# Optimization experiments

Measured on AMD Instinct MI355X. Metric: run time of the kernel, lower is better.

## Reference

```python
"""Hybrid decoder trunk: DEPTH post-norm (DeepNorm) layers, each with
  (1) a parallel-head-group token mixer: one combined input projection whose columns are
      partitioned between a causal Conformer convolution group and a chunked gated linear
      attention (GLA) group; group outputs are concatenated and passed through one output
      projection,
  (2) 4-head cross-attention into 256 fixed memory tokens,
  (3) a dense SwiGLU FFN.
Each sub-layer: x <- LayerNorm(alpha * x + f(x)), alpha = (2*DEPTH)^(1/4).
Inputs: x (BATCH, SEQ, D_MODEL), mem (BATCH, 256, D_MODEL), per-layer weights stacked on a
leading DEPTH axis. Output: (BATCH, SEQ, D_MODEL).
"""
import math
import jax, jax.numpy as jnp
from jax import lax
import numpy as np

D_MODEL = 1024
BATCH = 4
SEQ = 8192
DEPTH = 4

D_MIX = D_MODEL
CONV_DIM = D_MIX // 2
CONV_WIDTH = 31
GLA_HEADS = 4
GLA_VAL_DIM = D_MIX // 2
GLA_HEAD_V = GLA_VAL_DIM // GLA_HEADS
GLA_KEY_DIM = GLA_VAL_DIM // 2
GLA_HEAD_K = GLA_KEY_DIM // GLA_HEADS
GATE_RANK = 16
GATE_TAU = 16.0
GLA_CHUNK = 64
IN_COLS = 2 * CONV_DIM + 2 * GLA_KEY_DIM + 2 * GLA_VAL_DIM + GATE_RANK
MEM_LEN = 256
X_HEADS = 4
X_HEAD_DIM = D_MODEL // X_HEADS
D_FF = int(math.ceil(8 * D_MODEL / 3 / 256) * 256)
DEEPNORM_ALPHA = (2 * DEPTH) ** 0.25
DEEPNORM_BETA = (8 * DEPTH) ** -0.25
LN_EPS = 1e-5


def layer_norm(x, g, b):
    xf = x.astype(jnp.float32)
    mu = jnp.mean(xf, axis=-1, keepdims=True)
    xc = xf - mu
    var = jnp.mean(xc * xc, axis=-1, keepdims=True)
    return (xc * lax.rsqrt(var + LN_EPS) * g.astype(jnp.float32) + b.astype(jnp.float32)).astype(x.dtype)


def rms_norm(x, g):
    xf = x.astype(jnp.float32)
    ms = jnp.mean(xf * xf, axis=-1, keepdims=True)
    return (xf * lax.rsqrt(ms + LN_EPS) * g.astype(jnp.float32)).astype(x.dtype)


def causal_depthwise_conv(u, w, b):
    c = u.shape[-1]
    y = lax.conv_general_dilated(
        u, w[:, None, :].astype(u.dtype), window_strides=(1,),
        padding=[(w.shape[0] - 1, 0)],
        dimension_numbers=("NWC", "WIO", "NWC"),
        feature_group_count=c)
    return y + b


def gla_chunked(q, k, v, log_a):
    """Causal gated linear attention, chunkwise form.
    q, k, log_a: (B, T, H, dk); v: (B, T, H, dv). Recurrence per head:
      S_t = diag(a_t) S_{t-1} + k_t^T v_t,  o_t = q_t S_t."""
    out_dtype = v.dtype
    bsz, t, h, dk = q.shape
    dv = v.shape[-1]
    n = t // GLA_CHUNK

    def to_chunks(z):
        return z.astype(jnp.float32).reshape(bsz, n, GLA_CHUNK, h, z.shape[-1]).transpose(0, 3, 1, 2, 4)

    qc = to_chunks(q) * (dk ** -0.5)
    kc, vc, gc = to_chunks(k), to_chunks(v), to_chunks(log_a)
    bcum = jnp.cumsum(gc, axis=3)
    b_last = bcum[:, :, :, -1:, :]
    qe = qc * jnp.exp(bcum)
    ke = kc * jnp.exp(-bcum)
    kd = kc * jnp.exp(b_last - bcum)
    causal = jnp.tril(jnp.ones((GLA_CHUNK, GLA_CHUNK), dtype=bool))
    att = jnp.einsum("bhncd,bhnsd->bhncs", qe, ke)
    att = jnp.where(causal, att, 0.0)
    o_intra = jnp.einsum("bhncs,bhnse->bhnce", att, vc)
    upd = jnp.einsum("bhncd,bhnce->bhnde", kd, vc)
    decay = jnp.exp(b_last[:, :, :, 0, :])

    def step(state, inp):
        dec, u = inp
        return dec[..., None] * state + u, state

    s0 = jnp.zeros((bsz, h, dk, dv), jnp.float32)
    _, s_prev = lax.scan(step, s0, (jnp.moveaxis(decay, 2, 0), jnp.moveaxis(upd, 2, 0)))
    s_prev = jnp.moveaxis(s_prev, 0, 2)
    o_inter = jnp.einsum("bhncd,bhnde->bhnce", qe, s_prev)
    o = (o_intra + o_inter).transpose(0, 2, 3, 1, 4).reshape(bsz, t, h, dv)
    return o.astype(out_dtype)


def hybrid_mixer(h, w_in, w_a2, b_a, conv_w, conv_b, conv_ln_g, conv_ln_b, gla_norm_g, w_out):
    bsz, t, _ = h.shape
    proj = h @ w_in
    cuts = np.cumsum([CONV_DIM, CONV_DIM, GLA_KEY_DIM, GLA_KEY_DIM, GLA_VAL_DIM, GLA_VAL_DIM]).tolist()
    c_a, c_g, q, k, v, r, a_low = jnp.split(proj, cuts, axis=-1)
    u = c_a * jax.nn.sigmoid(c_g)
    u = causal_depthwise_conv(u, conv_w, conv_b)
    u = jax.nn.silu(layer_norm(u, conv_ln_g, conv_ln_b))
    z = a_low @ w_a2 + b_a
    log_a = jax.nn.log_sigmoid(z.astype(jnp.float32)) / GATE_TAU
    heads = lambda y, d: y.reshape(bsz, t, GLA_HEADS, d)
    o = gla_chunked(heads(q, GLA_HEAD_K), heads(k, GLA_HEAD_K), heads(v, GLA_HEAD_V),
                    heads(log_a, GLA_HEAD_K))
    o = rms_norm(o, gla_norm_g) * jax.nn.silu(heads(r, GLA_HEAD_V))
    o = o.reshape(bsz, t, GLA_VAL_DIM)
    return jnp.concatenate([u, o], axis=-1) @ w_out


def memory_cross_attention(x, mem, w_q, w_kv, w_o):
    bsz, t, _ = x.shape
    q = (x @ w_q).reshape(bsz, t, X_HEADS, X_HEAD_DIM)
    kv = mem @ w_kv
    k, v = jnp.split(kv, 2, axis=-1)
    k = k.reshape(bsz, MEM_LEN, X_HEADS, X_HEAD_DIM)
    v = v.reshape(bsz, MEM_LEN, X_HEADS, X_HEAD_DIM)
    s = jnp.einsum("bthd,bmhd->bhtm", q.astype(jnp.float32), k.astype(jnp.float32)) * (X_HEAD_DIM ** -0.5)
    p = jax.nn.softmax(s, axis=-1).astype(v.dtype)
    o = jnp.einsum("bhtm,bmhd->bthd", p, v).reshape(bsz, t, D_MODEL)
    return o @ w_o


def swiglu(x, w_in, w_out):
    g, u = jnp.split(x @ w_in, 2, axis=-1)
    return (jax.nn.silu(g) * u) @ w_out


def setup_inputs(seed: int = 0) -> dict:
    key = jax.random.key(seed)
    ks = jax.random.split(key, 24)
    nrm = lambda k, shape, scale: jax.random.normal(k, shape, jnp.float32) * scale
    gain = lambda k, shape: 1.0 + nrm(k, shape, 0.02)
    L = DEPTH
    return {
        "x": nrm(ks[0], (BATCH, SEQ, D_MODEL), 1.0),
        "mem": nrm(ks[1], (BATCH, MEM_LEN, D_MODEL), 1.0),
        "ln0_g": gain(ks[2], (D_MODEL,)),
        "ln0_b": nrm(ks[3], (D_MODEL,), 0.02),
        "w_in": nrm(ks[4], (L, D_MODEL, IN_COLS), D_MODEL ** -0.5),
        "w_a2": nrm(ks[5], (L, GATE_RANK, GLA_KEY_DIM), GATE_RANK ** -0.5),
        "b_a": nrm(ks[6], (L, GLA_KEY_DIM), 0.01),
        "conv_w": nrm(ks[7], (L, CONV_WIDTH, CONV_DIM), CONV_WIDTH ** -0.5),
        "conv_b": nrm(ks[8], (L, CONV_DIM), 0.02),
        "conv_ln_g": gain(ks[9], (L, CONV_DIM)),
        "conv_ln_b": nrm(ks[10], (L, CONV_DIM), 0.02),
        "gla_norm_g": gain(ks[11], (L, GLA_HEAD_V)),
        "w_mix_out": nrm(ks[12], (L, D_MIX, D_MODEL), DEEPNORM_BETA * D_MIX ** -0.5),
        "ln1_g": gain(ks[13], (L, D_MODEL)),
        "ln1_b": nrm(ks[14], (L, D_MODEL), 0.02),
        "w_xq": nrm(ks[15], (L, D_MODEL, D_MODEL), D_MODEL ** -0.5),
        "w_xkv": jnp.concatenate([
            nrm(ks[16], (L, D_MODEL, D_MODEL), D_MODEL ** -0.5),
            nrm(jax.random.fold_in(ks[16], 1), (L, D_MODEL, D_MODEL), DEEPNORM_BETA * D_MODEL ** -0.5)], axis=-1),
        "w_xo": nrm(ks[17], (L, D_MODEL, D_MODEL), DEEPNORM_BETA * D_MODEL ** -0.5),
        "ln2_g": gain(ks[18], (L, D_MODEL)),
        "ln2_b": nrm(ks[19], (L, D_MODEL), 0.02),
        "w_ffn_in": nrm(ks[20], (L, D_MODEL, 2 * D_FF), D_MODEL ** -0.5),
        "w_ffn_out": nrm(ks[21], (L, D_FF, D_MODEL), DEEPNORM_BETA * D_FF ** -0.5),
        "ln3_g": gain(ks[22], (L, D_MODEL)),
        "ln3_b": nrm(ks[23], (L, D_MODEL), 0.02),
    }


def reference(x, mem, ln0_g, ln0_b, w_in, w_a2, b_a, conv_w, conv_b, conv_ln_g, conv_ln_b,
              gla_norm_g, w_mix_out, ln1_g, ln1_b, w_xq, w_xkv, w_xo, ln2_g, ln2_b,
              w_ffn_in, w_ffn_out, ln3_g, ln3_b):
    h = layer_norm(x, ln0_g, ln0_b)
    for l in range(DEPTH):
        mix = hybrid_mixer(h, w_in[l], w_a2[l], b_a[l], conv_w[l], conv_b[l], conv_ln_g[l],
                           conv_ln_b[l], gla_norm_g[l], w_mix_out[l])
        h = layer_norm(DEEPNORM_ALPHA * h + mix, ln1_g[l], ln1_b[l])
        xa = memory_cross_attention(h, mem, w_xq[l], w_xkv[l], w_xo[l])
        h = layer_norm(DEEPNORM_ALPHA * h + xa, ln2_g[l], ln2_b[l])
        ff = swiglu(h, w_ffn_in[l], w_ffn_out[l])
        h = layer_norm(DEEPNORM_ALPHA * h + ff, ln3_g[l], ln3_b[l])
    return h
```

## Files before the change

kernel.hip:

```cpp
#include <hip/hip_runtime.h>
#include <hip/hip_cooperative_groups.h>
#include <cstdio>
#include <cstdint>

typedef unsigned short bf16_t;
typedef unsigned u32x4 __attribute__((ext_vector_type(4)));
typedef float f32x4 __attribute__((ext_vector_type(4)));

constexpr int D = 1024, BATCH = 4, SEQ = 8192, DEPTH = 4, M = BATCH * SEQ;
constexpr int IN_COLS = 2576, PROJ_LD = 2560, MEM_LEN = 256, D_FF = 2816;
constexpr int C_CA = 0, C_CG = 512, C_Q = 1024, C_K = 1280, C_V = 1536, C_R = 2048, C_AL = 2560;
constexpr float LN_EPS = 1e-5f;
constexpr float ALPHA = 1.681792830507429f;

constexpr size_t MiB = 1u << 20;
constexpr size_t WS_CTL = 0;
constexpr size_t WS_K = 8 * MiB;
constexpr size_t WS_VT = 16 * MiB;
constexpr size_t WS_MEMB = 24 * MiB;
constexpr size_t WS_MEMP = 26 * MiB;
constexpr size_t WS_ALOW = 28 * MiB;
constexpr size_t WS_DEC = 29 * MiB;
constexpr size_t WS_CNT = 0;
constexpr size_t WS_BAR = 65536;
constexpr size_t WS_CSP = 1 * MiB;
constexpr size_t WS_CS = 6 * MiB;
constexpr size_t WS_SLOTS = 30 * MiB;
constexpr size_t WS_MUR = 31 * MiB;
constexpr size_t WS_WT = 32 * MiB;
constexpr size_t WS_HB = 160 * MiB;
constexpr size_t WS_PROJ = 224 * MiB;
constexpr size_t WS_Q = 224 * MiB;
constexpr size_t WS_ACT = 224 * MiB;
constexpr size_t WS_UPD = 384 * MiB;
constexpr size_t WS_MIXIN = 448 * MiB;
constexpr size_t WS_END = 512 * MiB;

__host__ __device__ __forceinline__ int key_of_slot(int p) { const int e = p & 7, kg = (p >> 3) & 3; return (p & ~31) + 16 * (e >> 2) + 4 * kg + (e & 3); }
__host__ __device__ __forceinline__ int slot_of_key(int k) { const int w = k & 31; return (k & ~31) + 8 * ((w >> 2) & 3) + 4 * (w >> 4) + (w & 3); }

__device__ __forceinline__ float bf2f(bf16_t b) { return __uint_as_float(((unsigned)b) << 16); }
__device__ __forceinline__ bf16_t f2bf(float f) { unsigned u = __float_as_uint(f); return (bf16_t)((u + 0x7fffu + ((u >> 16) & 1u)) >> 16); }
__device__ __forceinline__ float ldf(const float* p) { return *p; }
__device__ __forceinline__ float ldf(const bf16_t* p) { return bf2f(*p); }
__device__ __forceinline__ float sigmoidf_(float x) { return 1.f / (1.f + __expf(-x)); }
__device__ __forceinline__ float siluf_(float x) { return x / (1.f + __expf(-x)); }
__device__ __forceinline__ float wave_sum(float v) {
#pragma unroll
    for (int o = 1; o < 64; o <<= 1) v += __shfl_xor(v, o);
    return v;
}
__device__ __forceinline__ float wave_max(float v) {
#pragma unroll
    for (int o = 1; o < 64; o <<= 1) v = fmaxf(v, __shfl_xor(v, o));
    return v;
}

namespace pg8 {
#define PG8_LAS __attribute__((address_space(3)))
typedef unsigned short bf16_t;
typedef short bf16x8 __attribute__((ext_vector_type(8)));
typedef float f32x4 __attribute__((ext_vector_type(4)));
typedef unsigned u32x4 __attribute__((ext_vector_type(4)));
constexpr int BM = 256, BK = 64, HALF = 128, HTB = HALF * BK * 2  , STAGE_BYTES = 8 * HTB, NXCD = 8, WGM = 8;

__host__ __device__ __forceinline__ int lds_byte(int r, int c) { const int st = (r >> 4) * 2 + (c >> 5), rr = r & 15, cc = c & 31, ob = rr * 64 + cc * 2; return st * 1024 + (ob ^ (((ob >> 9) & 1) << 5)); }
__host__ __device__ __forceinline__ void stage_rc(int b, int& R, int& C) { const int st = b / 1024, sb = b % 1024, swz = sb ^ (((sb >> 9) & 1) << 5); R = (st >> 1) * 16 + swz / 64; C = (st & 1) * 32 + (swz % 64) / 2; }
__host__ __device__ __forceinline__ int perm32(int rho) { const int n = rho >> 4, i = rho & 15; return 8 * (i >> 2) + 4 * n + (i & 3); }

struct Unit { int pm, pn; };
struct Gemm { const bf16_t* A; const bf16_t* Bt; int M, N, K; };

struct StaticOrder {
    int nM, nN, nwg, G, c;
    __host__ __device__ void init(int M, int N, int G_, int c_) { nM = M / BM; nN = N / BM; nwg = nM * nN; G = G_; c = c_; }
    __host__ __device__ bool next(int i, Unit& u) const {
        const long L = (long)i * G + c; if (L >= nwg) return false;
        int wgid = (int)L; { const int q = nwg / NXCD, r = nwg % NXCD, xcd = wgid % NXCD, off = wgid / NXCD; wgid = (xcd < r ? xcd * (q + 1) : r * (q + 1) + (xcd - r) * q) + off; }
        const int nig = WGM * nN, gid = wgid / nig, fm = gid * WGM, gsz = (nM - fm) < WGM ? (nM - fm) : WGM;
        u.pm = fm + ((wgid % nig) % gsz); u.pn = (wgid % nig) / gsz; return true;
    }
    __device__ __forceinline__ void a_ready(const Unit&) const {}
    __device__ __forceinline__ void done(const Unit&) const {}
};


template <int MM, int NN> struct StaticOrderT {
    static constexpr int nM = MM / BM, nN = NN / BM, nwg = nM * nN;
    int G, c;
    __host__ __device__ void init(int G_, int c_) { G = G_; c = c_; }
    __host__ __device__ bool next(int i, Unit& u) const {
        const long L = (long)i * G + c; if (L >= nwg) return false;
        int wgid = (int)L; { constexpr int q = nwg / NXCD, r = nwg % NXCD; const int xcd = wgid % NXCD, off = wgid / NXCD; wgid = (xcd < r ? xcd * (q + 1) : r * (q + 1) + (xcd - r) * q) + off; }
        constexpr int nig = WGM * nN; const int gid = wgid / nig, fm = gid * WGM, gsz = (nM - fm) < WGM ? (nM - fm) : WGM;
        u.pm = fm + ((wgid % nig) % gsz); u.pn = (wgid % nig) / gsz; return true;
    }
    __device__ __forceinline__ void a_ready(const Unit&) const {}
    __device__ __forceinline__ void done(const Unit&) const {}
};
typedef float f32x2 __attribute__((ext_vector_type(2)));
__device__ __forceinline__ unsigned cvt_pk_bf16(float lo, float hi) { unsigned r; asm volatile("v_cvt_pk_bf16_f32 %0, %1, %2" : "=v"(r) : "v"(lo), "v"(hi)); return r; }
__device__ __forceinline__ u32x4 pack8(const f32x4 v0, const f32x4 v1) { u32x4 w; w.x = cvt_pk_bf16(v0[0], v0[1]); w.y = cvt_pk_bf16(v0[2], v0[3]); w.z = cvt_pk_bf16(v1[0], v1[1]); w.w = cvt_pk_bf16(v1[2], v1[3]); return w; }
__device__ __forceinline__ float silu_fast(float x) { return x * __builtin_amdgcn_rcpf(1.f + __expf(-x)); }
struct EpiBf16 {
    static constexpr bool PERM = true, AFTER_DRAIN = false;
    bf16_t* O; int ldc;
    __device__ __forceinline__ void operator()(const f32x4 (&acc)[2][2][4][2], const Unit& u, int wr, int wc, int fr, int fq) const {
        const int row0 = u.pm * BM + wr * 64 + fr, col0 = u.pn * BM + wc * 32 + 8 * fq;
#pragma unroll
        for (int ai = 0; ai < 2; ++ai)
#pragma unroll
            for (int m = 0; m < 4; ++m) { bf16_t* rowp = O + (size_t)(row0 + ai * HALF + m * 16) * ldc + col0;
#pragma unroll
                for (int bj = 0; bj < 2; ++bj) *(u32x4*)(rowp + bj * HALF) = pack8(acc[ai][bj][m][0], acc[ai][bj][m][1]); }
    }
};
struct EpiProj {
    static constexpr bool PERM = true, AFTER_DRAIN = false;
    bf16_t* O; bf16_t* AL;
    __device__ __forceinline__ void operator()(const f32x4 (&acc)[2][2][4][2], const Unit& u, int wr, int wc, int fr, int fq) const {
        const int row0 = u.pm * BM + wr * 64 + fr, col0 = u.pn * BM + wc * 32 + 8 * fq;
        if (u.pn < 10) {
#pragma unroll
            for (int ai = 0; ai < 2; ++ai)
#pragma unroll
                for (int m = 0; m < 4; ++m) { bf16_t* rowp = O + (size_t)(row0 + ai * HALF + m * 16) * 2560 + col0;
#pragma unroll
                    for (int bj = 0; bj < 2; ++bj) *(u32x4*)(rowp + bj * HALF) = pack8(acc[ai][bj][m][0], acc[ai][bj][m][1]); }
        } else if (wc == 0 && fq < 2) {
#pragma unroll
            for (int ai = 0; ai < 2; ++ai)
#pragma unroll
                for (int m = 0; m < 4; ++m) *(u32x4*)(AL + (size_t)(row0 + ai * HALF + m * 16) * 16 + 8 * fq) = pack8(acc[ai][0][m][0], acc[ai][0][m][1]);
        }
    }
};
struct EpiRes {
    static constexpr bool PERM = false, AFTER_DRAIN = false;
    float* HF; float alpha; static constexpr int ldc = 1024;
    __device__ __forceinline__ void operator()(const f32x4 (&acc)[2][2][4][2], const Unit& u, int wr, int wc, int fr, int fq) const {
        const int row0 = u.pm * BM + wr * 64 + fr, col0 = u.pn * BM + wc * 32 + 4 * fq;
#pragma unroll
        for (int ai = 0; ai < 2; ++ai)
#pragma unroll
            for (int m = 0; m < 4; ++m) { float* rowp = HF + (size_t)(row0 + ai * HALF + m * 16) * ldc + col0;
#pragma unroll
                for (int bj = 0; bj < 2; ++bj)
#pragma unroll
                    for (int n = 0; n < 2; ++n) { f32x4* p = (f32x4*)(rowp + bj * HALF + n * 16); const f32x4 h = *p; *p = h * alpha + acc[ai][bj][m][n]; } }
    }
};
struct EpiSwiglu {
    static constexpr bool PERM = true, AFTER_DRAIN = false;
    bf16_t* O; static constexpr int ldc = 2816;
    __device__ __forceinline__ void operator()(const f32x4 (&acc)[2][2][4][2], const Unit& u, int wr, int wc, int fr, int fq) const {
        const int row0 = u.pm * BM + wr * 64 + fr, col0 = u.pn * HALF + wc * 32 + 8 * fq;
#pragma unroll
        for (int ai = 0; ai < 2; ++ai)
#pragma unroll
            for (int m = 0; m < 4; ++m) { f32x4 a0, a1;
#pragma unroll
                for (int j = 0; j < 4; ++j) { a0[j] = silu_fast(acc[ai][0][m][0][j]) * acc[ai][1][m][0][j]; a1[j] = silu_fast(acc[ai][0][m][1][j]) * acc[ai][1][m][1][j]; }
                *(u32x4*)(O + (size_t)(row0 + ai * HALF + m * 16) * ldc + col0) = pack8(a0, a1); }
    }
};

__device__ __forceinline__ void row_stats8(const float* MUR, int row0, float (&mu)[2][4], float (&rs)[2][4]) {
#pragma unroll
    for (int ai = 0; ai < 2; ++ai)
#pragma unroll
        for (int m = 0; m < 4; ++m) { const f32x2 t = *(const f32x2*)(MUR + 2 * (size_t)(row0 + ai * HALF + m * 16)); mu[ai][m] = t.x; rs[ai][m] = t.y; }
}
struct EpiBf16LN {
    static constexpr bool PERM = true, AFTER_DRAIN = false;
    bf16_t* O; int ldc; const float* MUR; const float* cs; const float* cb;
    __device__ __forceinline__ void operator()(const f32x4 (&acc)[2][2][4][2], const Unit& u, int wr, int wc, int fr, int fq) const {
        const int row0 = u.pm * BM + wr * 64 + fr, col0 = u.pn * BM + wc * 32 + 8 * fq;
        float mu[2][4], rs[2][4]; row_stats8(MUR, row0, mu, rs);
#pragma unroll
        for (int bj = 0; bj < 2; ++bj) { const f32x4 s0 = *(const f32x4*)(cs + col0 + bj * HALF), s1 = *(const f32x4*)(cs + col0 + bj * HALF + 4), b0 = *(const f32x4*)(cb + col0 + bj * HALF), b1 = *(const f32x4*)(cb + col0 + bj * HALF + 4);
#pragma unroll
            for (int ai = 0; ai < 2; ++ai)
#pragma unroll
                for (int m = 0; m < 4; ++m) { const f32x4 v0 = (acc[ai][bj][m][0] - s0 * mu[ai][m]) * rs[ai][m] + b0, v1 = (acc[ai][bj][m][1] - s1 * mu[ai][m]) * rs[ai][m] + b1;
                    *(u32x4*)(O + (size_t)(row0 + ai * HALF + m * 16) * ldc + col0 + bj * HALF) = pack8(v0, v1); } }
    }
};
struct EpiProjLN {
    static constexpr bool PERM = true, AFTER_DRAIN = false;
    bf16_t* O; bf16_t* AL; const float* MUR; const float* cs; const float* cb;
    __device__ __forceinline__ void operator()(const f32x4 (&acc)[2][2][4][2], const Unit& u, int wr, int wc, int fr, int fq) const {
        const int row0 = u.pm * BM + wr * 64 + fr, col0 = u.pn * BM + wc * 32 + 8 * fq;
        float mu[2][4], rs[2][4]; row_stats8(MUR, row0, mu, rs);
        if (u.pn < 10) {
#pragma unroll
            for (int bj = 0; bj < 2; ++bj) { const f32x4 s0 = *(const f32x4*)(cs + col0 + bj * HALF), s1 = *(const f32x4*)(cs + col0 + bj * HALF + 4), b0 = *(const f32x4*)(cb + col0 + bj * HALF), b1 = *(const f32x4*)(cb + col0 + bj * HALF + 4);
#pragma unroll
                for (int ai = 0; ai < 2; ++ai)
#pragma unroll
                    for (int m = 0; m < 4; ++m) { const f32x4 v0 = (acc[ai][bj][m][0] - s0 * mu[ai][m]) * rs[ai][m] + b0, v1 = (acc[ai][bj][m][1] - s1 * mu[ai][m]) * rs[ai][m] + b1;
                        *(u32x4*)(O + (size_t)(row0 + ai * HALF + m * 16) * 2560 + col0 + bj * HALF) = pack8(v0, v1); } }
        } else if (wc == 0 && fq < 2) {
            const f32x4 s0 = *(const f32x4*)(cs + col0), s1 = *(const f32x4*)(cs + col0 + 4), b0 = *(const f32x4*)(cb + col0), b1 = *(const f32x4*)(cb + col0 + 4);
#pragma unroll
            for (int ai = 0; ai < 2; ++ai)
#pragma unroll
                for (int m = 0; m < 4; ++m) { const f32x4 v0 = (acc[ai][0][m][0] - s0 * mu[ai][m]) * rs[ai][m] + b0, v1 = (acc[ai][0][m][1] - s1 * mu[ai][m]) * rs[ai][m] + b1;
                    *(u32x4*)(AL + (size_t)(row0 + ai * HALF + m * 16) * 16 + 8 * fq) = pack8(v0, v1); }
        }
    }
};
struct EpiSwigluLN {
    static constexpr bool PERM = true, AFTER_DRAIN = false;
    bf16_t* O; const float* MUR; const float* cs; const float* cb; static constexpr int ldc = 2816;
    __device__ __forceinline__ void operator()(const f32x4 (&acc)[2][2][4][2], const Unit& u, int wr, int wc, int fr, int fq) const {
        const int row0 = u.pm * BM + wr * 64 + fr, wrow = u.pn * BM + wc * 32 + 8 * fq, col0 = u.pn * HALF + wc * 32 + 8 * fq;
        float mu[2][4], rs[2][4]; row_stats8(MUR, row0, mu, rs);
        const f32x4 sg0 = *(const f32x4*)(cs + wrow), sg1 = *(const f32x4*)(cs + wrow + 4), bg0 = *(const f32x4*)(cb + wrow), bg1 = *(const f32x4*)(cb + wrow + 4);
        const f32x4 su0 = *(const f32x4*)(cs + wrow + HALF), su1 = *(const f32x4*)(cs + wrow + HALF + 4), bu0 = *(const f32x4*)(cb + wrow + HALF), bu1 = *(const f32x4*)(cb + wrow + HALF + 4);
#pragma unroll
        for (int ai = 0; ai < 2; ++ai)
#pragma unroll
            for (int m = 0; m < 4; ++m) {
                const f32x4 g0 = (acc[ai][0][m][0] - sg0 * mu[ai][m]) * rs[ai][m] + bg0, g1 = (acc[ai][0][m][1] - sg1 * mu[ai][m]) * rs[ai][m] + bg1;
                const f32x4 u0 = (acc[ai][1][m][0] - su0 * mu[ai][m]) * rs[ai][m] + bu0, u1 = (acc[ai][1][m][1] - su1 * mu[ai][m]) * rs[ai][m] + bu1;
                f32x4 a0, a1;
#pragma unroll
                for (int j = 0; j < 4; ++j) { a0[j] = silu_fast(g0[j]) * u0[j]; a1[j] = silu_fast(g1[j]) * u1[j]; }
                *(u32x4*)(O + (size_t)(row0 + ai * HALF + m * 16) * ldc + col0) = pack8(a0, a1); }
    }
};
struct EpiResLN {
    static constexpr bool PERM = false, AFTER_DRAIN = false;
    const float* Xin; float* Yout; bf16_t* YB; float* MUR; const float* gp; const float* bp; unsigned long long* slots; unsigned* cnt; float alpha; PG8_LAS unsigned char* lds;
    __device__ __forceinline__ void operator()(f32x4 (&acc)[2][2][4][2], const Unit& u, int wr, int wc, int fr, int fq) const {
        typedef unsigned u32x2 __attribute__((ext_vector_type(2)));
        const int row0 = u.pm * BM + wr * 64 + fr, col0 = u.pn * BM + wc * 32 + 4 * fq;
        float mu[2][4], rs[2][4]; row_stats8(MUR, row0, mu, rs);
#pragma unroll
        for (int bj = 0; bj < 2; ++bj)
#pragma unroll
            for (int n = 0; n < 2; ++n) { const f32x4 g4 = *(const f32x4*)(gp + col0 + bj * HALF + n * 16), b4 = *(const f32x4*)(bp + col0 + bj * HALF + n * 16);
#pragma unroll
                for (int ai = 0; ai < 2; ++ai)
#pragma unroll
                    for (int m = 0; m < 4; ++m) { const size_t off = (size_t)(row0 + ai * HALF + m * 16) * 1024 + col0 + bj * HALF + n * 16;
                        f32x4 yo;
                        if (Xin) yo = *(const f32x4*)(Xin + off);
                        else { const u32x2 t = *(const u32x2*)(YB + off); yo = (f32x4){__uint_as_float(t.x << 16), __uint_as_float(t.x & 0xffff0000u), __uint_as_float(t.y << 16), __uint_as_float(t.y & 0xffff0000u)}; }
                        const f32x4 yn = ((yo - mu[ai][m]) * rs[ai][m] * g4 + b4) * alpha + acc[ai][bj][m][n];
                        acc[ai][bj][m][n] = yn; if (Yout) *(f32x4*)(Yout + off) = yn;
                        u32x2 w; w.x = cvt_pk_bf16(yn[0], yn[1]); w.y = cvt_pk_bf16(yn[2], yn[3]); *(u32x2*)(YB + off) = w; } }
        PG8_LAS f32x2* P = (PG8_LAS f32x2*)(lds + 131072);
#pragma unroll
        for (int ai = 0; ai < 2; ++ai)
#pragma unroll
            for (int m = 0; m < 4; ++m) {
                float s = 0.f;
#pragma unroll
                for (int bj = 0; bj < 2; ++bj)
#pragma unroll
                    for (int n = 0; n < 2; ++n) { const f32x4 x = acc[ai][bj][m][n]; s += (x[0] + x[1]) + (x[2] + x[3]); }
                s += __shfl_xor(s, 16); s += __shfl_xor(s, 32);
                const float mw = s * (1.0f / 64.0f); float q = 0.f;
#pragma unroll
                for (int bj = 0; bj < 2; ++bj)
#pragma unroll
                    for (int n = 0; n < 2; ++n) { const f32x4 d = acc[ai][bj][m][n] - mw; q += (d[0] * d[0] + d[1] * d[1]) + (d[2] * d[2] + d[3] * d[3]); }
                q += __shfl_xor(q, 16); q += __shfl_xor(q, 32);
                if (fq == 0) P[(ai * HALF + wr * 64 + m * 16 + fr) * 4 + wc] = (f32x2){mw, q};
            }
        asm volatile("s_waitcnt lgkmcnt(0)" ::: "memory"); __builtin_amdgcn_s_barrier(); asm volatile("" ::: "memory");
        const int wid = wr * 4 + wc, lane = fq * 16 + fr, row = wid * 32 + (lane & 31);
        if (lane < 32) {
            const f32x2 a = P[row * 4 + 0], b = P[row * 4 + 1], c = P[row * 4 + 2], d = P[row * 4 + 3];
            const float mt = (a.x + b.x + c.x + d.x) * 0.25f;
            const float da = a.x - mt, db = b.x - mt, dc = c.x - mt, dd = d.x - mt;
            const float m2 = (a.y + b.y) + (c.y + d.y) + 64.0f * ((da * da + db * db) + (dc * dc + dd * dd));
            __hip_atomic_store(slots + ((size_t)(u.pm * BM + row) * 4 + u.pn), ((unsigned long long)__float_as_uint(m2) << 32) | __float_as_uint(mt), __ATOMIC_RELAXED, __HIP_MEMORY_SCOPE_AGENT);
        }
        asm volatile("s_waitcnt vmcnt(0)" ::: "memory");
        unsigned old = 0u;
        if (lane == 0) old = __hip_atomic_fetch_add(cnt + u.pm, 1u, __ATOMIC_RELAXED, __HIP_MEMORY_SCOPE_AGENT);
        old = (unsigned)__builtin_amdgcn_readfirstlane((int)old);
        if (old == 31u) {
#pragma unroll
            for (int rr = 0; rr < 4; ++rr) { const int r = lane * 4 + rr; const unsigned long long* sl = slots + (size_t)(u.pm * BM + r) * 4; float mt[4], m2[4], ms = 0.f;
#pragma unroll
                for (int t = 0; t < 4; ++t) { const unsigned long long w = __hip_atomic_load(sl + t, __ATOMIC_RELAXED, __HIP_MEMORY_SCOPE_AGENT); mt[t] = __uint_as_float((unsigned)w); m2[t] = __uint_as_float((unsigned)(w >> 32)); ms += mt[t]; }
                const float mean = ms * 0.25f; float q = 0.f;
#pragma unroll
                for (int t = 0; t < 4; ++t) { const float dm = mt[t] - mean; q += m2[t] + 256.0f * dm * dm; }
                *(f32x2*)(MUR + 2 * (size_t)(u.pm * BM + r)) = (f32x2){mean, 1.0f / sqrtf(q * (1.0f / 1024.0f) + 1e-5f)}; }
        }
    }
};

template <class Epi, class Sched, bool ALIGN_EPI, bool SP2, int KC>
__device__ __forceinline__ void gemm_phase(PG8_LAS unsigned char* lds, const Gemm g, const Sched& S, const Epi& E, const int tid) {
    const int wid = __builtin_amdgcn_readfirstlane(tid >> 6), lane = tid & 63, wr = wid >> 2, wc = wid & 3, fr = lane & 15, fq = lane >> 4;
    constexpr int K = KC, nt = K / BK;
    unsigned voffA[2], voffB[2];
#pragma unroll
    for (int i = 0; i < 2; ++i) { int R, C; stage_rc(tid * 16 + i * 8192, R, C); const int Rb = Epi::PERM ? ((R & ~31) + perm32(R & 31)) : R;
        voffA[i] = (unsigned)(R * K + C) * 2u; voffB[i] = (unsigned)(Rb * K + C) * 2u; }
    const size_t kstep = (size_t)(BK * 2);
    const size_t hstep = (size_t)HALF * K * 2;
    const size_t tstep = 2 * hstep;
    const unsigned ldsw = (unsigned)wid * 1024u;
    const int aoff = lds_byte(wr * 64 + fr, fq * 8), boff = lds_byte(wc * 32 + fr, fq * 8);
#define PG8_SA(b, h) (((b) * 2 + (h)) * HTB)
#define PG8_SB(b, h) ((4 + (b) * 2 + (h)) * HTB)
#define PG8_STAGE(bufoff, gbase, voff) do { _Pragma("unroll") for (int _i = 0; _i < 2; ++_i) \
        __builtin_amdgcn_global_load_lds((const unsigned*)((const char*)(gbase) + (voff)[_i]), (PG8_LAS unsigned*)(lds + (bufoff) + ldsw + _i * 8192), 16, 0, 0); } while (0)
#define PG8_LDA(dst, b, h) do { _Pragma("unroll") for (int m = 0; m < 4; ++m) _Pragma("unroll") for (int k = 0; k < 2; ++k) dst[m][k] = *(const PG8_LAS bf16x8*)(lds + PG8_SA(b, h) + aoff + m * 2048 + k * 1024); } while (0)
#define PG8_LDB(dst, b, h) do { _Pragma("unroll") for (int n = 0; n < 2; ++n) _Pragma("unroll") for (int k = 0; k < 2; ++k) dst[n][k] = *(const PG8_LAS bf16x8*)(lds + PG8_SB(b, h) + boff + n * 2048 + k * 1024); } while (0)
#define PG8_MMA(ai, bj, At, Bt) do { __builtin_amdgcn_s_setprio(1); _Pragma("unroll") for (int m = 0; m < 4; ++m) _Pragma("unroll") for (int n = 0; n < 2; ++n) _Pragma("unroll") for (int k = 0; k < 2; ++k) \
        acc[ai][bj][m][n] = __builtin_amdgcn_mfma_f32_16x16x32_bf16(Bt[n][k], At[m][k], acc[ai][bj][m][n], 0, 0, 0); __builtin_amdgcn_s_setprio(0); } while (0)
#define PG8_WAIT_V(n) asm volatile("s_waitcnt vmcnt(" #n ")" ::: "memory")
#define PG8_WAIT_L(n) asm volatile("s_waitcnt lgkmcnt(" #n ")" ::: "memory")
#define PG8_BAR __builtin_amdgcn_s_barrier()
#define PG8_SCHED __builtin_amdgcn_sched_barrier(0)
    Unit cur, nxt; int ui = 0;
    if (!S.next(0, cur)) return;
    f32x4 acc[2][2][4][2];
#pragma unroll
    for (int a = 0; a < 2; ++a)
#pragma unroll
        for (int b = 0; b < 2; ++b)
#pragma unroll
            for (int m = 0; m < 4; ++m)
#pragma unroll
                for (int n = 0; n < 2; ++n) acc[a][b][m][n] = (f32x4){0.f, 0.f, 0.f, 0.f};
    bf16x8 At[4][2], B0[2][2], B1[2][2];
    const char* cA = (const char*)g.A + (size_t)cur.pm * tstep; const char* cB = (const char*)g.Bt + (size_t)cur.pn * tstep;
    S.a_ready(cur);
    if constexpr (SP2) {
        PG8_STAGE(PG8_SB(0, 0), cB, voffB); PG8_STAGE(PG8_SB(0, 1), cB + hstep, voffB); PG8_STAGE(PG8_SA(0, 0), cA, voffA); PG8_STAGE(PG8_SA(0, 1), cA + hstep, voffA);
        if (wr == 1) PG8_BAR;
        PG8_WAIT_V(2); PG8_BAR;
        PG8_STAGE(PG8_SB(1, 0), cB + kstep, voffB); PG8_STAGE(PG8_SA(1, 0), cA + kstep, voffA); PG8_STAGE(PG8_SB(1, 1), cB + hstep + kstep, voffB);
        PG8_WAIT_V(6); PG8_BAR;
    } else {
        PG8_STAGE(PG8_SB(0, 0), cB, voffB); PG8_STAGE(PG8_SA(0, 0), cA, voffA); PG8_STAGE(PG8_SB(0, 1), cB + hstep, voffB); PG8_STAGE(PG8_SA(0, 1), cA + hstep, voffA);
        if (wr == 1) PG8_BAR;
        PG8_WAIT_V(4); PG8_BAR;
        PG8_STAGE(PG8_SB(1, 0), cB + kstep, voffB); PG8_STAGE(PG8_SA(1, 0), cA + kstep, voffA); PG8_STAGE(PG8_SB(1, 1), cB + hstep + kstep, voffB);
        PG8_WAIT_V(6); PG8_BAR;
    }
    for (;;) {
        const bool has_next = S.next(ui + 1, nxt);
        const char* nA = has_next ? (const char*)g.A + (size_t)nxt.pm * tstep : cA; const char* nB = has_next ? (const char*)g.Bt + (size_t)nxt.pn * tstep : cB;
        for (int t = 0; t < nt; t += 2) {
            const bool last = (t == nt - 2);
            const char* a1 = cA + (size_t)(t + 1) * kstep;
            const char* a2 = last ? nA : cA + (size_t)(t + 2) * kstep; const char* b2 = last ? nB : cB + (size_t)(t + 2) * kstep;
            const char* a3 = a2 + kstep; const char* b3 = b2 + kstep;
            if (last && has_next) S.a_ready(nxt);
            if constexpr (SP2) {
            PG8_LDB(B0, 0, 0); PG8_LDB(B1, 0, 1); PG8_SCHED; PG8_LDA(At, 0, 0); PG8_STAGE(PG8_SA(1, 1), a1 + hstep, voffA);
            PG8_WAIT_V(8); PG8_WAIT_L(0); PG8_BAR; PG8_MMA(0, 0, At, B0); PG8_MMA(0, 1, At, B1); PG8_BAR; PG8_SCHED;
            PG8_LDA(At, 0, 1); PG8_STAGE(PG8_SB(0, 0), b2, voffB); PG8_STAGE(PG8_SB(0, 1), b2 + hstep, voffB); PG8_STAGE(PG8_SA(0, 0), a2, voffA);
            PG8_WAIT_V(8); PG8_WAIT_L(0); PG8_BAR; PG8_MMA(1, 0, At, B0); PG8_MMA(1, 1, At, B1); PG8_BAR; PG8_SCHED;
            PG8_LDB(B0, 1, 0); PG8_LDB(B1, 1, 1); PG8_SCHED; PG8_LDA(At, 1, 0); PG8_STAGE(PG8_SA(0, 1), a2 + hstep, voffA);
            PG8_WAIT_V(8); PG8_WAIT_L(0); PG8_BAR; PG8_MMA(0, 0, At, B0); PG8_MMA(0, 1, At, B1); PG8_BAR; PG8_SCHED;
            PG8_LDA(At, 1, 1); PG8_STAGE(PG8_SB(1, 0), b3, voffB); PG8_STAGE(PG8_SB(1, 1), b3 + hstep, voffB); PG8_STAGE(PG8_SA(1, 0), a3, voffA);
            PG8_WAIT_V(8); PG8_WAIT_L(0); PG8_BAR; PG8_MMA(1, 0, At, B0); PG8_MMA(1, 1, At, B1); PG8_BAR; PG8_SCHED;
            } else {
            PG8_LDB(B0, 0, 0); PG8_SCHED; PG8_LDA(At, 0, 0); PG8_STAGE(PG8_SA(1, 1), a1 + hstep, voffA);
            PG8_WAIT_L(8); PG8_BAR; PG8_WAIT_L(0); PG8_MMA(0, 0, At, B0); PG8_BAR; PG8_SCHED;
            PG8_LDB(B1, 0, 1); PG8_STAGE(PG8_SB(0, 0), b2, voffB);
            PG8_BAR; PG8_WAIT_L(0); PG8_MMA(0, 1, At, B1); PG8_BAR;
            PG8_LDA(At, 0, 1); PG8_STAGE(PG8_SA(0, 0), a2, voffA);
            PG8_BAR; PG8_WAIT_L(0); PG8_MMA(1, 0, At, B0); PG8_BAR; PG8_SCHED;
            PG8_STAGE(PG8_SB(0, 1), b2 + hstep, voffB);
            PG8_WAIT_V(6); PG8_BAR; PG8_MMA(1, 1, At, B1); PG8_BAR;
            PG8_LDB(B0, 1, 0); PG8_SCHED; PG8_LDA(At, 1, 0); PG8_STAGE(PG8_SA(0, 1), a2 + hstep, voffA);
            PG8_WAIT_L(8); PG8_BAR; PG8_WAIT_L(0); PG8_MMA(0, 0, At, B0); PG8_BAR; PG8_SCHED;
            PG8_LDB(B1, 1, 1); PG8_STAGE(PG8_SB(1, 0), b3, voffB);
            PG8_BAR; PG8_WAIT_L(0); PG8_MMA(0, 1, At, B1); PG8_BAR;
            PG8_LDA(At, 1, 1); PG8_STAGE(PG8_SA(1, 0), a3, voffA);
            PG8_BAR; PG8_WAIT_L(0); PG8_MMA(1, 0, At, B0); PG8_BAR; PG8_SCHED;
            PG8_STAGE(PG8_SB(1, 1), b3 + hstep, voffB);
            PG8_WAIT_V(6); PG8_BAR; PG8_MMA(1, 1, At, B1); PG8_BAR;
            }
        }
        if constexpr (ALIGN_EPI) { if (wr == 0) PG8_BAR; }
        if constexpr (!Epi::AFTER_DRAIN) { E(acc, cur, wr, wc, fr, fq); S.done(cur); }
        if (!has_next) break;
#pragma unroll
        for (int a = 0; a < 2; ++a)
#pragma unroll
            for (int b = 0; b < 2; ++b)
#pragma unroll
                for (int m = 0; m < 4; ++m)
#pragma unroll
                    for (int n = 0; n < 2; ++n) acc[a][b][m][n] = (f32x4){0.f, 0.f, 0.f, 0.f};
        cur = nxt; cA = nA; cB = nB; ++ui;
        if constexpr (ALIGN_EPI) { if (wr == 1) PG8_BAR; }
    }
    PG8_WAIT_V(0);
    if constexpr (!ALIGN_EPI) { if (wr == 0) PG8_BAR; }
    PG8_BAR;
    if constexpr (Epi::AFTER_DRAIN) { E.fused(acc, cur, wr, wc, fr, fq, lds, wid, lane); S.done(cur); }
#undef PG8_SA
#undef PG8_SB
#undef PG8_STAGE
#undef PG8_LDA
#undef PG8_LDB
#undef PG8_MMA
#undef PG8_WAIT_V
#undef PG8_WAIT_L
#undef PG8_BAR
#undef PG8_SCHED
}
}
namespace cg = cooperative_groups;
#define LAS __attribute__((address_space(3)))
#define LDS_WAIT() asm volatile("s_waitcnt lgkmcnt(0)" ::: "memory")
constexpr int NWAVES = 8, LDS_BYTES = 147456;
constexpr size_t WT_XK = 0, WT_XV = (size_t)4096 * 1024, WT_L0 = (size_t)2 * 4096 * 1024, WT_LSTRIDE = 14680064;
constexpr size_t WO_IN = 0, WO_MIX = 2883584, WO_XQ = WO_MIX + 1048576, WO_XO = WO_XQ + 1048576, WO_FF1 = WO_XO + 1048576, WO_FF2 = WO_FF1 + 5767168;
static_assert(WO_FF2 + 2883584 == WT_LSTRIDE && (WT_L0 + 4 * WT_LSTRIDE) * 2 == 128 * MiB, "weight map");
constexpr int I_IN = 16 * 81, I_SQ = 512, I_XKV = 1024, I_FF1 = 16 * 176, I_FF2 = 44 * 32, I_LAYER = I_IN + 3 * I_SQ + I_XKV + I_FF1 + I_FF2;

struct Args { const float* in[24]; float* out; unsigned char* ws; int ph_lo, ph_hi, sub, pad; };

__device__ __forceinline__ unsigned pk2(float lo, float hi) { return (unsigned)f2bf(lo) | ((unsigned)f2bf(hi) << 16); }
__device__ __forceinline__ void cvt_item(const float* W, int K, int N, int k0, int n0, bf16_t* dst, LAS float* scr, int lane) {
#pragma unroll
    for (int i = 0; i < 32; ++i) { const int kk = 2 * i + (lane >> 5), n = n0 + (lane & 31); scr[kk * 33 + (lane & 31)] = n < N ? W[(size_t)(k0 + kk) * N + n] : 0.f; }
    LDS_WAIT(); asm volatile("" ::: "memory");
    const int c = lane & 7;
#pragma unroll
    for (int j = 0; j < 4; ++j) { const int n = (lane >> 3) + 8 * j; const LAS float* s = scr + (8 * c) * 33 + n;
        u32x4 o; o.x = pk2(s[0 * 33], s[1 * 33]); o.y = pk2(s[2 * 33], s[3 * 33]); o.z = pk2(s[4 * 33], s[5 * 33]); o.w = pk2(s[6 * 33], s[7 * 33]);
        *(u32x4*)(dst + (size_t)n * K + k0 + 8 * c) = o; }
    LDS_WAIT(); asm volatile("" ::: "memory");
}
__device__ __forceinline__ void ln_row(const float* in, float* outf, bf16_t* outb, const float* g, const float* b, int lane) {
    const f32x4* xr = (const f32x4*)in + lane;
    f32x4 v[4]; float s = 0.f;
#pragma unroll
    for (int j = 0; j < 4; ++j) { v[j] = xr[64 * j]; s += (v[j].x + v[j].y) + (v[j].z + v[j].w); }
    const float mean = wave_sum(s) * (1.f / D); float s2 = 0.f;
#pragma unroll
    for (int j = 0; j < 4; ++j) { v[j] = v[j] - mean; s2 += (v[j].x * v[j].x + v[j].y * v[j].y) + (v[j].z * v[j].z + v[j].w * v[j].w); }
    const float rstd = rsqrtf(wave_sum(s2) * (1.f / D) + LN_EPS);
#pragma unroll
    for (int j = 0; j < 4; ++j) {
        const int c = (64 * j + lane) * 4;
        const f32x4 o = v[j] * rstd * *(const f32x4*)(g + c) + *(const f32x4*)(b + c);
        *((f32x4*)outf + 64 * j + lane) = o;
        *(unsigned long long*)(outb + c) = (unsigned long long)pk2(o.x, o.y) | ((unsigned long long)pk2(o.z, o.w) << 32);
    }
}


__device__ __forceinline__ void cvt_item_ln(const float* W, int K, int N, int k0, int n0, bf16_t* dst, LAS float* scr, int lane, const float* g, const float* b, float* csp, float* cbp) {
    float cs = 0.f, cb = 0.f;
#pragma unroll
    for (int i = 0; i < 32; ++i) { const int kk = 2 * i + (lane >> 5), n = n0 + (lane & 31); const float w = n < N ? W[(size_t)(k0 + kk) * N + n] : 0.f; const float wg = w * g[k0 + kk];
        scr[kk * 33 + (lane & 31)] = wg; cs += bf2f(f2bf(wg)); cb += b[k0 + kk] * w; }
    cs += __shfl_xor(cs, 32); cb += __shfl_xor(cb, 32);
    if (lane < 32) { csp[lane] = cs; cbp[lane] = cb; }
    LDS_WAIT(); asm volatile("" ::: "memory");
    const int c = lane & 7;
#pragma unroll
    for (int j = 0; j < 4; ++j) { const int n = (lane >> 3) + 8 * j; const LAS float* s = scr + (8 * c) * 33 + n;
        u32x4 o; o.x = pk2(s[0 * 33], s[1 * 33]); o.y = pk2(s[2 * 33], s[3 * 33]); o.z = pk2(s[4 * 33], s[5 * 33]); o.w = pk2(s[6 * 33], s[7 * 33]);
        *(u32x4*)(dst + (size_t)n * K + k0 + 8 * c) = o; }
    LDS_WAIT(); asm volatile("" ::: "memory");
}
__device__ __forceinline__ void x_row(const float* in, bf16_t* outb, float* mur, int lane) {
    const f32x4* xr = (const f32x4*)in + lane;
    f32x4 v[4]; float s = 0.f;
#pragma unroll
    for (int j = 0; j < 4; ++j) { v[j] = xr[64 * j]; s += (v[j].x + v[j].y) + (v[j].z + v[j].w);
        *(unsigned long long*)(outb + (64 * j + lane) * 4) = (unsigned long long)pk2(v[j].x, v[j].y) | ((unsigned long long)pk2(v[j].z, v[j].w) << 32); }
    const float mean = wave_sum(s) * (1.f / D); float s2 = 0.f;
#pragma unroll
    for (int j = 0; j < 4; ++j) { const f32x4 d = v[j] - mean; s2 += (d.x * d.x + d.y * d.y) + (d.z * d.z + d.w * d.w); }
    const float rstd = rsqrtf(wave_sum(s2) * (1.f / D) + LN_EPS);
    if (lane == 0) { mur[0] = mean; mur[1] = rstd; }
}
__device__ __forceinline__ void ln_row_f32(float* io, const float* g, const float* b, int lane) {
    f32x4* xr = (f32x4*)io + lane;
    f32x4 v[4]; float s = 0.f;
#pragma unroll
    for (int j = 0; j < 4; ++j) { v[j] = xr[64 * j]; s += (v[j].x + v[j].y) + (v[j].z + v[j].w); }
    const float mean = wave_sum(s) * (1.f / D); float s2 = 0.f;
#pragma unroll
    for (int j = 0; j < 4; ++j) { v[j] = v[j] - mean; s2 += (v[j].x * v[j].x + v[j].y * v[j].y) + (v[j].z * v[j].z + v[j].w * v[j].w); }
    const float rstd = rsqrtf(wave_sum(s2) * (1.f / D) + LN_EPS);
#pragma unroll
    for (int j = 0; j < 4; ++j) { const int c = (64 * j + lane) * 4; xr[64 * j] = v[j] * rstd * *(const f32x4*)(g + c) + *(const f32x4*)(b + c); }
}

__device__ __forceinline__ void alow_rows(const bf16_t* YB, const bf16_t* Wal, const float* MUR, const float* cs, const float* cb, bf16_t* ALOW, int gw, int NGW, int lane) {
    typedef short bf16x8_t __attribute__((ext_vector_type(8)));
    typedef unsigned u32x2_t __attribute__((ext_vector_type(2)));
    const int i = lane & 15, kg = lane >> 4;
    for (int rb = gw; rb < M / 16; rb += NGW) {
        const bf16_t* ap = YB + (size_t)(rb * 16 + i) * 1024 + 8 * kg; const bf16_t* wp = Wal + (size_t)i * 1024 + 8 * kg;
        f32x4 acc0 = (f32x4){0.f, 0.f, 0.f, 0.f}, acc1 = acc0;
#pragma unroll
        for (int s0 = 0; s0 < 32; s0 += 8) { bf16x8_t af[8], wf[8];
#pragma unroll
            for (int s = 0; s < 8; ++s) { af[s] = *(const bf16x8_t*)(ap + 32 * (s0 + s)); wf[s] = *(const bf16x8_t*)(wp + 32 * (s0 + s)); }
#pragma unroll
            for (int s = 0; s < 8; s += 2) { acc0 = __builtin_amdgcn_mfma_f32_16x16x32_bf16(wf[s], af[s], acc0, 0, 0, 0); acc1 = __builtin_amdgcn_mfma_f32_16x16x32_bf16(wf[s + 1], af[s + 1], acc1, 0, 0, 0); } }
        const float mu = MUR[2 * (size_t)(rb * 16 + i)], rs = MUR[2 * (size_t)(rb * 16 + i) + 1];
        const f32x4 c4 = *(const f32x4*)(cs + 4 * kg), b4 = *(const f32x4*)(cb + 4 * kg);
        const f32x4 z = ((acc0 + acc1) - c4 * mu) * rs + b4;
        u32x2_t w; w.x = pk2(z[0], z[1]); w.y = pk2(z[2], z[3]);
        *(u32x2_t*)(ALOW + (size_t)(rb * 16 + i) * 16 + 4 * kg) = w;
    }
}
#define XB_TMO      128
#define XB_XCNT(j)  (256  + 64 * (j))
#define XB_XSUB(j)  (1280 + 64 * (j))
#define XB_XGEN(j)  (2304 + 64 * (j))
#define XB_TOP      3328
#define XB_TOPGEN   3392
#define XCD_BAR_WORDS 3456
#define XB_SPIN_CAP (1u << 18)

__device__ __forceinline__ unsigned xb_ld(unsigned* p)              { return __hip_atomic_load(p, __ATOMIC_RELAXED, __HIP_MEMORY_SCOPE_AGENT); }
__device__ __forceinline__ unsigned xb_add(unsigned* p, unsigned v) { return __hip_atomic_fetch_add(p, v, __ATOMIC_RELAXED, __HIP_MEMORY_SCOPE_AGENT); }
__device__ __forceinline__ unsigned xb_xcc_id() { return (unsigned)__builtin_amdgcn_s_getreg((3 << 11) | 20) & 0xFu; }
#define XB_SPIN(cond, bar) do { unsigned _sp = 0; while (cond) { __builtin_amdgcn_s_sleep(1); \
    if ((++_sp & 255u) == 0u) { if (xb_ld(&(bar)[XB_TMO])) break; if (_sp > XB_SPIN_CAP) { atomicAdd(&(bar)[XB_TMO], 1u); break; } } } } while (0)

struct XcdBarrier {
    unsigned* bar; unsigned x;
    volatile LAS unsigned* st;
};

__device__ __forceinline__ XcdBarrier xcd_barrier_post(unsigned* bar, volatile LAS unsigned* st) {
    XcdBarrier b; b.bar = bar; b.x = xb_xcc_id(); b.st = st;
    if (threadIdx.x == 0) (void)xb_add(&bar[XB_XCNT(b.x)], 1u);
    return b;
}
__device__ __forceinline__ void xcd_barrier_complete(unsigned* bar, unsigned x, unsigned& nloc, unsigned& nx) {
    const unsigned G = gridDim.x * gridDim.y * gridDim.z;
    unsigned sum, cnt, mine, sp = 0u;
    for (;;) {
        sum = 0u; cnt = 0u; mine = 0u;
#pragma unroll
        for (unsigned j = 0; j < 16; ++j) { const unsigned c = xb_ld(&bar[XB_XCNT(j)]); sum += c; cnt += (c > 0u) ? 1u : 0u; mine = (j == x) ? c : mine; }
        if (sum == G) break;
        __builtin_amdgcn_s_sleep(1);
        if ((++sp & 255u) == 0u) { if (xb_ld(&bar[XB_TMO])) break; if (sp > XB_SPIN_CAP) { atomicAdd(&bar[XB_TMO], 1u); break; } }
    }
    nloc = mine > 0u ? mine : 1u; nx = cnt > 0u ? cnt : 1u;
}

__device__ __forceinline__ void xcd_barrier(const XcdBarrier& b) {
    asm volatile("s_waitcnt vmcnt(0)" ::: "memory");
    __syncthreads();
    if (threadIdx.x == 0) {
        unsigned* bar = b.bar;
        __builtin_amdgcn_s_waitcnt(0);
        unsigned nloc = b.st[0], nx = b.st[1];
        if (nloc == 0u) { xcd_barrier_complete(bar, b.x, nloc, nx); b.st[0] = nloc; b.st[1] = nx; }
        const unsigned old = xb_add(&bar[XB_XSUB(b.x)], 1u);
        const unsigned gen = old / nloc;
        if (old + 1u == (gen + 1u) * nloc) {
            __builtin_amdgcn_fence(__ATOMIC_RELEASE, "agent");
            asm volatile("s_waitcnt vmcnt(0)" ::: "memory");
            const unsigned og = xb_add(&bar[XB_TOP], 1u);
            const unsigned tg = og / nx;
            if (og + 1u == (tg + 1u) * nx) xb_add(&bar[XB_TOPGEN], 1u);
            else XB_SPIN(xb_ld(&bar[XB_TOPGEN]) == tg, bar);
            __builtin_amdgcn_fence(__ATOMIC_ACQUIRE, "agent");
            xb_add(&bar[XB_XGEN(b.x)], 1u);
            asm volatile("s_waitcnt vmcnt(0)" ::: "memory");
        } else {
            XB_SPIN(xb_ld(&bar[XB_XGEN(b.x)]) == gen, bar);
            __builtin_amdgcn_fence(__ATOMIC_ACQUIRE, "agent");
            asm volatile("s_waitcnt vmcnt(0)" ::: "memory");
        }
    }
    __syncthreads();
}

template <bool REL, bool ACQ> __device__ __forceinline__ void xcd_barrier_v(const XcdBarrier& b) {
    asm volatile("s_waitcnt vmcnt(0)" ::: "memory");
    __syncthreads();
    if (threadIdx.x == 0) {
        unsigned* bar = b.bar;
        __builtin_amdgcn_s_waitcnt(0);
        unsigned nloc = b.st[0], nx = b.st[1];
        if (nloc == 0u) { xcd_barrier_complete(bar, b.x, nloc, nx); b.st[0] = nloc; b.st[1] = nx; }
        const unsigned old = xb_add(&bar[XB_XSUB(b.x)], 1u);
        const unsigned gen = old / nloc;
        if (old + 1u == (gen + 1u) * nloc) {
            if (REL) __builtin_amdgcn_fence(__ATOMIC_RELEASE, "agent");
            asm volatile("s_waitcnt vmcnt(0)" ::: "memory");
            const unsigned og = xb_add(&bar[XB_TOP], 1u);
            const unsigned tg = og / nx;
            if (og + 1u == (tg + 1u) * nx) xb_add(&bar[XB_TOPGEN], 1u);
            else XB_SPIN(xb_ld(&bar[XB_TOPGEN]) == tg, bar);
            if (ACQ) __builtin_amdgcn_fence(__ATOMIC_ACQUIRE, "agent");
            xb_add(&bar[XB_XGEN(b.x)], 1u);
            asm volatile("s_waitcnt vmcnt(0)" ::: "memory");
        } else {
            XB_SPIN(xb_ld(&bar[XB_XGEN(b.x)]) == gen, bar);
            if (ACQ) __builtin_amdgcn_fence(__ATOMIC_ACQUIRE, "agent");
            asm volatile("s_waitcnt vmcnt(0)" ::: "memory");
        }
    }
    __syncthreads();
}
typedef short bf16x8_t __attribute__((ext_vector_type(8)));
typedef unsigned u32x2_t __attribute__((ext_vector_type(2)));
__device__ __forceinline__ unsigned cvtpk(float lo, float hi) { unsigned r; asm volatile("v_cvt_pk_bf16_f32 %0, %1, %2" : "=v"(r) : "v"(lo), "v"(hi)); return r; }
__device__ __forceinline__ void att_stage(LAS unsigned char* lds, const bf16_t* src, int pitch, int tid) {
    const int r0 = tid >> 5, ch = tid & 31;
    const bf16_t* g0 = src + (size_t)r0 * pitch + ch * 8;
    LAS unsigned char* l0 = lds + r0 * 512 + ((ch ^ r0) << 4);
    u32x4 v[16];
#pragma unroll
    for (int x = 0; x < 16; ++x) v[x] = *(const u32x4*)(g0 + (size_t)(16 * x) * pitch);
#pragma unroll
    for (int x = 0; x < 16; ++x) *(LAS u32x4*)(l0 + x * 8192) = v[x];
}
__device__ __forceinline__ void att_phase(LAS unsigned char* lds, const bf16_t* Kl, const bf16_t* Vl, const bf16_t* Qb, bf16_t* Ob, int G, int tid) {
    for (int u = blockIdx.x; u < (M / 256) * 4; u += G) {
        asm volatile("" : "+v"(tid));
        const int lane = tid & 63, wave = __builtin_amdgcn_readfirstlane(tid >> 6), j = lane & 15, kg = lane >> 4;
        const int h = u & 3, pm = u >> 2, b = pm >> 5;
        att_stage(lds, Kl + (size_t)(b * 256) * 4096 + h * 256, 4096, tid);
        const bf16_t* qrow = Qb + (size_t)(pm * 256 + 16 * wave + j) * 1024 + h * 256;
        bf16_t* orow = Ob + (size_t)(pm * 256 + 16 * wave + j) * 1024 + h * 256;
        __syncthreads();
        const LAS unsigned char* fbase = lds + j * 512;
        const float cs = 0.0625f * 1.4426950408889634f;
        bf16x8_t pf[2][8]; float inv[2];
#pragma unroll
        for (int hf = 0; hf < 2; ++hf) {
            bf16x8_t qf[8];
#pragma unroll
            for (int s = 0; s < 8; ++s) qf[s] = *(const bf16x8_t*)(qrow + (size_t)hf * 128 * 1024 + 32 * s + 8 * kg);
            f32x4 acc[16];
#pragma unroll
            for (int kb = 0; kb < 16; ++kb) acc[kb] = (f32x4){0.f, 0.f, 0.f, 0.f};
#pragma unroll
            for (int s = 0; s < 8; ++s)
#pragma unroll
                for (int kb = 0; kb < 16; ++kb) { const bf16x8_t af = *(const LAS bf16x8_t*)(fbase + kb * 8192 + (((4 * s + kg) ^ j) << 4));
                    acc[kb] = __builtin_amdgcn_mfma_f32_16x16x32_bf16(af, qf[s], acc[kb], 0, 0, 0); }
            float mx = acc[0][0];
#pragma unroll
            for (int kb = 0; kb < 16; ++kb) mx = fmaxf(fmaxf(mx, fmaxf(acc[kb][0], acc[kb][1])), fmaxf(acc[kb][2], acc[kb][3]));
            mx = fmaxf(mx, __shfl_xor(mx, 16)); mx = fmaxf(mx, __shfl_xor(mx, 32));
            const float mxc = mx * cs; float sum = 0.f;
#pragma unroll
            for (int t = 0; t < 8; ++t) { f32x4 p0, p1;
#pragma unroll
                for (int e = 0; e < 4; ++e) { p0[e] = __builtin_amdgcn_exp2f(acc[2 * t][e] * cs - mxc); p1[e] = __builtin_amdgcn_exp2f(acc[2 * t + 1][e] * cs - mxc); }
                sum += (p0[0] + p0[1]) + (p0[2] + p0[3]) + (p1[0] + p1[1]) + (p1[2] + p1[3]);
                u32x4 w; w.x = cvtpk(p0[0], p0[1]); w.y = cvtpk(p0[2], p0[3]); w.z = cvtpk(p1[0], p1[1]); w.w = cvtpk(p1[2], p1[3]); pf[hf][t] = __builtin_bit_cast(bf16x8_t, w); }
            sum += __shfl_xor(sum, 16); sum += __shfl_xor(sum, 32);
            inv[hf] = 1.f / sum;
            __builtin_amdgcn_sched_barrier(0);
        }
        __syncthreads();
        att_stage(lds, Vl + (size_t)(h * 256) * 1024 + b * 256, 1024, tid);
        __syncthreads();
#pragma unroll
        for (int hf = 0; hf < 2; ++hf) {
#pragma unroll
            for (int db = 0; db < 16; ++db) {
                f32x4 o = (f32x4){0.f, 0.f, 0.f, 0.f};
#pragma unroll
                for (int t = 0; t < 8; ++t) { const bf16x8_t af = *(const LAS bf16x8_t*)(fbase + db * 8192 + (((4 * t + kg) ^ j) << 4));
                    o = __builtin_amdgcn_mfma_f32_16x16x32_bf16(af, pf[hf][t], o, 0, 0, 0); }
                u32x2_t w; w.x = cvtpk(o[0] * inv[hf], o[1] * inv[hf]); w.y = cvtpk(o[2] * inv[hf], o[3] * inv[hf]);
                *(u32x2_t*)(orow + (size_t)hf * 128 * 1024 + 16 * db + 4 * kg) = w;
            }
        }
        __syncthreads();
    }
}

__device__ __forceinline__ void conv_phase(LAS unsigned char* lds, const bf16_t* PROJ, const float* cw, const float* cb, const float* lg, const float* lb, bf16_t* MIXIN, int G, int tid) {
    LAS float* U = (LAS float*)lds;
    for (int u = blockIdx.x; u < M / 32; u += G) {
        asm volatile("" : "+v"(tid));
        const int lane = tid & 63, wave = __builtin_amdgcn_readfirstlane(tid >> 6);
        const int row0 = u * 32, t0 = row0 % SEQ;
        const int c = tid;
        float w[31];
#pragma unroll
        for (int k = 0; k < 31; ++k) w[k] = cw[k * 512 + c];
        const float bias = cb[c];
#pragma unroll
        for (int pass = 0; pass < 8; ++pass) { const int rr = pass * 8 + wave;
            if (rr < 62) { f32x4 o0 = (f32x4){0.f, 0.f, 0.f, 0.f}, o1 = o0;
                if (t0 - 30 + rr >= 0) { const bf16_t* pr = PROJ + (size_t)(row0 - 30 + rr) * PROJ_LD + 8 * lane;
                    const u32x4 a = *(const u32x4*)(pr + C_CA), g = *(const u32x4*)(pr + C_CG);
#pragma unroll
                    for (int x = 0; x < 4; ++x) { const float a0 = __uint_as_float(a[x] << 16), a1 = __uint_as_float(a[x] & 0xffff0000u), g0 = __uint_as_float(g[x] << 16), g1 = __uint_as_float(g[x] & 0xffff0000u);
                        const float u0 = a0 * __builtin_amdgcn_rcpf(1.f + __expf(-g0)), u1 = a1 * __builtin_amdgcn_rcpf(1.f + __expf(-g1));
                        if (x < 2) { o0[2 * x] = u0; o0[2 * x + 1] = u1; } else { o1[2 * x - 4] = u0; o1[2 * x - 3] = u1; } } }
                *(LAS f32x4*)(U + rr * 512 + 8 * lane) = o0; *(LAS f32x4*)(U + rr * 512 + 8 * lane + 4) = o1; } }
        __syncthreads();
        float y[32];
#pragma unroll
        for (int blk = 0; blk < 4; ++blk) { float win[38];
#pragma unroll
            for (int x = 0; x < 38; ++x) win[x] = U[(8 * blk + x) * 512 + c];
#pragma unroll
            for (int o = 0; o < 8; ++o) { float acc = bias;
#pragma unroll
                for (int k = 0; k < 31; ++k) acc += w[k] * win[o + k];
                y[8 * blk + o] = acc; } }
        __syncthreads();
#pragma unroll
        for (int tt = 0; tt < 32; ++tt) U[tt * 512 + c] = y[tt];
        __syncthreads();
#pragma unroll
        for (int q = 0; q < 4; ++q) { const int tt = 4 * wave + q;
            f32x4 a = *(const LAS f32x4*)(U + tt * 512 + 8 * lane), b = *(const LAS f32x4*)(U + tt * 512 + 8 * lane + 4);
            const float mean = wave_sum((a[0] + a[1]) + (a[2] + a[3]) + (b[0] + b[1]) + (b[2] + b[3])) * (1.f / 512.f);
            a = a - mean; b = b - mean;
            const float var = wave_sum((a[0] * a[0] + a[1] * a[1]) + (a[2] * a[2] + a[3] * a[3]) + (b[0] * b[0] + b[1] * b[1]) + (b[2] * b[2] + b[3] * b[3])) * (1.f / 512.f);
            const float rstd = rsqrtf(var + LN_EPS);
            a = a * rstd * *(const f32x4*)(lg + 8 * lane) + *(const f32x4*)(lb + 8 * lane); b = b * rstd * *(const f32x4*)(lg + 8 * lane + 4) + *(const f32x4*)(lb + 8 * lane + 4);
#pragma unroll
            for (int x = 0; x < 4; ++x) { a[x] = pg8::silu_fast(a[x]); b[x] = pg8::silu_fast(b[x]); }
            *(u32x4*)(MIXIN + (size_t)(row0 + tt) * D + 8 * lane) = pg8::pack8(a, b); }
        __syncthreads();
    }
}

typedef float f32x16_t __attribute__((ext_vector_type(16)));
constexpr int GP = 72;
__device__ __forceinline__ int slot32(int c) { const int w = c & 15; return (c & ~15) + 8 * ((w >> 2) & 1) + (w & 3) + 4 * (w >> 3); }
__device__ __forceinline__ void gla_bcum(const bf16_t* ALOW, const float* wa2, const float* ba, int row0, int h, int lane, int wave, float (&bc)[8], float (&bl)[8]) {
    const u32x4 a0 = *(const u32x4*)(ALOW + (size_t)(row0 + lane) * 16), a1 = *(const u32x4*)(ALOW + (size_t)(row0 + lane) * 16 + 8);
    float al[16];
#pragma unroll
    for (int x = 0; x < 4; ++x) { al[2 * x] = __uint_as_float(a0[x] << 16); al[2 * x + 1] = __uint_as_float(a0[x] & 0xffff0000u); al[8 + 2 * x] = __uint_as_float(a1[x] << 16); al[8 + 2 * x + 1] = __uint_as_float(a1[x] & 0xffff0000u); }
#pragma unroll
    for (int x = 0; x < 8; ++x) { const int col = h * 64 + 8 * wave + x; float z = ba[col];
#pragma unroll
        for (int i = 0; i < 16; ++i) z += al[i] * wa2[i * 256 + col];
        float la = (fminf(z, 0.f) - __logf(1.f + __expf(-fabsf(z)))) * (1.f / 16.f);
        la += __builtin_bit_cast(float, __builtin_amdgcn_update_dpp(0, __builtin_bit_cast(int, la), 0x111, 0xf, 0xf, true));
        la += __builtin_bit_cast(float, __builtin_amdgcn_update_dpp(0, __builtin_bit_cast(int, la), 0x112, 0xf, 0xf, true));
        la += __builtin_bit_cast(float, __builtin_amdgcn_update_dpp(0, __builtin_bit_cast(int, la), 0x114, 0xf, 0xf, true));
        la += __builtin_bit_cast(float, __builtin_amdgcn_update_dpp(0, __builtin_bit_cast(int, la), 0x118, 0xf, 0xf, true));
        const float t0 = __builtin_bit_cast(float, __builtin_amdgcn_readlane(__builtin_bit_cast(int, la), 15)), t1 = __builtin_bit_cast(float, __builtin_amdgcn_readlane(__builtin_bit_cast(int, la), 31)),
                    t2 = __builtin_bit_cast(float, __builtin_amdgcn_readlane(__builtin_bit_cast(int, la), 47)), t3 = __builtin_bit_cast(float, __builtin_amdgcn_readlane(__builtin_bit_cast(int, la), 63));
        la += (lane >= 48) ? (t0 + t1) + t2 : (lane >= 32) ? t0 + t1 : (lane >= 16) ? t0 : 0.f;
        bc[x] = la; bl[x] = ((t0 + t1) + t2) + t3; }
}
__device__ __forceinline__ void unpack8(const u32x4 v, float (&f)[8]) {
#pragma unroll
    for (int x = 0; x < 4; ++x) { f[2 * x] = __uint_as_float(v[x] << 16); f[2 * x + 1] = __uint_as_float(v[x] & 0xffff0000u); }
}
__device__ __forceinline__ void gla_g1_phase(LAS unsigned char* lds, const bf16_t* PROJ, const bf16_t* ALOW, const float* wa2, const float* ba, float* UPD, float* DEC, int G, int tid) {
    LAS bf16_t* KD = (LAS bf16_t*)lds; LAS bf16_t* VT = (LAS bf16_t*)(lds + 18432);
    for (int u = blockIdx.x; u < 2048; u += G) {
        asm volatile("" : "+v"(tid));
        const int lane = tid & 63, wave = __builtin_amdgcn_readfirstlane(tid >> 6);
        const int bh = u >> 7, n = u & 127, b = bh >> 2, h = bh & 3, row0 = b * SEQ + n * 64;
        float bc[8], bl[8];
        gla_bcum(ALOW, wa2, ba, row0, h, lane, wave, bc, bl);
        const bf16_t* pr = PROJ + (size_t)(row0 + lane) * PROJ_LD;
        float kf[8]; unpack8(*(const u32x4*)(pr + C_K + h * 64 + 8 * wave), kf);
#pragma unroll
        for (int x = 0; x < 8; ++x) KD[(8 * wave + x) * GP + lane] = f2bf(kf[x] * __expf(bl[x] - bc[x]));
        if (lane == 63) {
#pragma unroll
            for (int x = 0; x < 8; ++x) DEC[u * 64 + 8 * wave + x] = __expf(bl[x]); }
#pragma unroll
        for (int pc = 0; pc < 2; ++pc) { const int e0 = 64 * pc + 8 * wave; const u32x4 v = *(const u32x4*)(pr + C_V + h * 128 + e0);
#pragma unroll
            for (int x = 0; x < 4; ++x) { VT[(e0 + 2 * x) * GP + lane] = (bf16_t)(v[x] & 0xffffu); VT[(e0 + 2 * x + 1) * GP + lane] = (bf16_t)(v[x] >> 16); } }
        __syncthreads();
        const int eb = wave >> 1, dbk = wave & 1, i = lane & 31, kg = lane >> 5;
        f32x16_t acc;
#pragma unroll
        for (int r = 0; r < 16; ++r) acc[r] = 0.f;
#pragma unroll
        for (int s = 0; s < 4; ++s) { const bf16x8_t af = *(const LAS bf16x8_t*)(VT + (32 * eb + i) * GP + 16 * s + 8 * kg), bfr = *(const LAS bf16x8_t*)(KD + (32 * dbk + i) * GP + 16 * s + 8 * kg);
            acc = __builtin_amdgcn_mfma_f32_32x32x16_bf16(af, bfr, acc, 0, 0, 0); }
        float* up = UPD + ((size_t)u * 128 + 32 * eb + 4 * kg) * 64 + 32 * dbk + i;
#pragma unroll
        for (int r = 0; r < 16; ++r) up[((r & 3) + 8 * (r >> 2)) * 64] = acc[r];
        __syncthreads();
    }
}
__device__ __forceinline__ void gla_g2_phase(float* UPD, float* SP, const float* DEC, int G, int tid) {
    for (int g = blockIdx.x * 512 + tid; g < 16 * 8192; g += G * 512) {
        const int bh = g >> 13, ed = g & 8191, d = g & 63;
        const float* p = UPD + (size_t)bh * 128 * 8192 + ed; float* po = SP + (size_t)bh * 128 * 8192 + ed; const float* dc = DEC + bh * 128 * 64 + d;
        float S = 0.f;
        for (int n0 = 0; n0 < 128; n0 += 16) { float uu[16], dd[16];
#pragma unroll
            for (int x = 0; x < 16; ++x) { uu[x] = p[(size_t)(n0 + x) * 8192]; dd[x] = dc[(n0 + x) * 64]; }
#pragma unroll
            for (int x = 0; x < 16; ++x) { po[(size_t)(n0 + x) * 8192] = S; S = dd[x] * S + uu[x]; } }
    }
}
__device__ __forceinline__ void gla_g3_phase(LAS unsigned char* lds, const bf16_t* PROJ, const bf16_t* ALOW, const float* wa2, const float* ba, const float* gn, const float* UPD, bf16_t* MIXIN, int G, int tid) {
    LAS bf16_t* KE = (LAS bf16_t*)lds; LAS bf16_t* QE = (LAS bf16_t*)(lds + 9216); LAS bf16_t* VT = (LAS bf16_t*)(lds + 18432); LAS float* RED = (LAS float*)(lds + 36864);
    for (int u = blockIdx.x; u < 2048; u += G) {
        asm volatile("" : "+v"(tid));
        const int lane = tid & 63, wave = __builtin_amdgcn_readfirstlane(tid >> 6);
        const int bh = u >> 7, n = u & 127, b = bh >> 2, h = bh & 3, row0 = b * SEQ + n * 64;
        const int eb = wave >> 1, cb = wave & 1, i = lane & 31, kg = lane >> 5;
        const size_t row = (size_t)(row0 + 32 * cb + i);
        f32x4 spv[4][2]; u32x2_t rrv[4]; f32x4 g4v[4];
        { const float* sp = UPD + ((size_t)u * 128 + 32 * eb + i) * 64 + 8 * kg;
#pragma unroll
          for (int s = 0; s < 4; ++s) { spv[s][0] = *(const f32x4*)(sp + 16 * s); spv[s][1] = *(const f32x4*)(sp + 16 * s + 4); }
#pragma unroll
          for (int rg = 0; rg < 4; ++rg) { const int e = 32 * eb + 8 * rg + 4 * kg; g4v[rg] = *(const f32x4*)(gn + e); rrv[rg] = *(const u32x2_t*)(PROJ + row * PROJ_LD + C_R + h * 128 + e); } }
        { float bc[8], bl[8];
          gla_bcum(ALOW, wa2, ba, row0, h, lane, wave, bc, bl);
          const bf16_t* pr = PROJ + (size_t)(row0 + lane) * PROJ_LD;
          float qf[8], kf[8]; unpack8(*(const u32x4*)(pr + C_Q + h * 64 + 8 * wave), qf); unpack8(*(const u32x4*)(pr + C_K + h * 64 + 8 * wave), kf);
          f32x4 q0, q1, k0, k1;
#pragma unroll
          for (int x = 0; x < 4; ++x) { q0[x] = qf[x] * 0.125f * __expf(bc[x]); q1[x] = qf[4 + x] * 0.125f * __expf(bc[4 + x]); k0[x] = kf[x] * __expf(-bc[x]); k1[x] = kf[4 + x] * __expf(-bc[4 + x]); }
          *(LAS u32x4*)(QE + lane * GP + 8 * wave) = pg8::pack8(q0, q1); *(LAS u32x4*)(KE + lane * GP + 8 * wave) = pg8::pack8(k0, k1);
          const int pcol = slot32(lane);
#pragma unroll
          for (int pc = 0; pc < 2; ++pc) { const int e0 = 64 * pc + 8 * wave; const u32x4 v = *(const u32x4*)(pr + C_V + h * 128 + e0);
#pragma unroll
              for (int x = 0; x < 4; ++x) { VT[(e0 + 2 * x) * GP + pcol] = (bf16_t)(v[x] & 0xffffu); VT[(e0 + 2 * x + 1) * GP + pcol] = (bf16_t)(v[x] >> 16); } } }
        __syncthreads();
        bf16x8_t qb[4];
#pragma unroll
        for (int s = 0; s < 4; ++s) qb[s] = *(const LAS bf16x8_t*)(QE + (32 * cb + i) * GP + 16 * s + 8 * kg);
        f32x16_t o;
#pragma unroll
        for (int r = 0; r < 16; ++r) o[r] = 0.f;
#pragma unroll
        for (int sb = 0; sb < 2; ++sb) if (sb <= cb) {
            f32x16_t at;
#pragma unroll
            for (int r = 0; r < 16; ++r) at[r] = 0.f;
#pragma unroll
            for (int s = 0; s < 4; ++s) { const bf16x8_t af = *(const LAS bf16x8_t*)(KE + (32 * sb + i) * GP + 16 * s + 8 * kg); at = __builtin_amdgcn_mfma_f32_32x32x16_bf16(af, qb[s], at, 0, 0, 0); }
            if (sb == cb) {
#pragma unroll
                for (int r = 0; r < 16; ++r) if ((r & 3) + 8 * (r >> 2) + 4 * kg > i) at[r] = 0.f; }
#pragma unroll
            for (int sp = 0; sp < 2; ++sp) { u32x4 w; w.x = cvtpk(at[8 * sp + 0], at[8 * sp + 1]); w.y = cvtpk(at[8 * sp + 2], at[8 * sp + 3]); w.z = cvtpk(at[8 * sp + 4], at[8 * sp + 5]); w.w = cvtpk(at[8 * sp + 6], at[8 * sp + 7]);
                const bf16x8_t af = *(const LAS bf16x8_t*)(VT + (32 * eb + i) * GP + 32 * sb + 16 * sp + 8 * kg);
                o = __builtin_amdgcn_mfma_f32_32x32x16_bf16(af, __builtin_bit_cast(bf16x8_t, w), o, 0, 0, 0); }
        }
#pragma unroll
        for (int s = 0; s < 4; ++s) o = __builtin_amdgcn_mfma_f32_32x32x16_bf16(__builtin_bit_cast(bf16x8_t, pg8::pack8(spv[s][0], spv[s][1])), qb[s], o, 0, 0, 0);
        float ss = 0.f;
#pragma unroll
        for (int r = 0; r < 16; ++r) ss += o[r] * o[r];
        ss += __shfl_xor(ss, 32);
        if (kg == 0) RED[eb * 64 + 32 * cb + i] = ss;
        __syncthreads();
        const float tot = (RED[32 * cb + i] + RED[64 + 32 * cb + i]) + (RED[128 + 32 * cb + i] + RED[192 + 32 * cb + i]);
        const float rstd = rsqrtf(tot * (1.f / 128.f) + LN_EPS);
#pragma unroll
        for (int rg = 0; rg < 4; ++rg) { const int e = 32 * eb + 8 * rg + 4 * kg;
            const f32x4 g4 = g4v[rg]; const u32x2_t rr = rrv[rg];
            const float r0 = __uint_as_float(rr.x << 16), r1 = __uint_as_float(rr.x & 0xffff0000u), r2 = __uint_as_float(rr.y << 16), r3 = __uint_as_float(rr.y & 0xffff0000u);
            u32x2_t w; w.x = cvtpk(o[4 * rg] * rstd * g4[0] * pg8::silu_fast(r0), o[4 * rg + 1] * rstd * g4[1] * pg8::silu_fast(r1));
            w.y = cvtpk(o[4 * rg + 2] * rstd * g4[2] * pg8::silu_fast(r2), o[4 * rg + 3] * rstd * g4[3] * pg8::silu_fast(r3));
            *(u32x2_t*)(MIXIN + row * D + 512 + h * 128 + e) = w; }
        __syncthreads();
    }
}

#ifndef PROBE_MASK
#define PROBE_MASK 0
#endif
#ifndef ONE_LAUNCH
#define ONE_LAUNCH 1
#endif
constexpr int NPL = 10, NPH = 2 + NPL * DEPTH + 1;
enum { PK_IN = 0, PK_CG1, PK_G2, PK_G3, PK_MIX, PK_Q, PK_ATT, PK_XO, PK_FF1, PK_FF2 };
constexpr int CSN = 9472, CS_IN = 0, CS_Q = 2816, CS_FF1 = 3840;

__global__ void __launch_bounds__(NWAVES * 64) mega(Args a) {
    extern __shared__ __attribute__((aligned(16))) unsigned char lds_raw[];
    LAS unsigned char* lds = (LAS unsigned char*)lds_raw;
    const int wave = __builtin_amdgcn_readfirstlane(threadIdx.x >> 6);
    const int G = gridDim.x, gw = blockIdx.x * NWAVES + wave, NGW = G * NWAVES;
    unsigned char* ws = a.ws;
#define INP(k) ({ int k_ = (k); asm volatile("" : "+s"(k_)); a.in[k_]; })
    float* Y = a.out;
    bf16_t* WT = (bf16_t*)(ws + WS_WT); bf16_t* YB = (bf16_t*)(ws + WS_HB); bf16_t* PROJ = (bf16_t*)(ws + WS_PROJ); bf16_t* ALOW = (bf16_t*)(ws + WS_ALOW);
    bf16_t* MIXIN = (bf16_t*)(ws + WS_MIXIN); bf16_t* Qb = (bf16_t*)(ws + WS_Q); bf16_t* ACT = (bf16_t*)(ws + WS_ACT);
    bf16_t* Kb = (bf16_t*)(ws + WS_K); bf16_t* Vt = (bf16_t*)(ws + WS_VT); bf16_t* MEMB = (bf16_t*)(ws + WS_MEMB); bf16_t* MEMP = (bf16_t*)(ws + WS_MEMP);
    float* UPD = (float*)(ws + WS_UPD); float* DEC = (float*)(ws + WS_DEC);
    float* CSP = (float*)(ws + WS_CSP); float* CS = (float*)(ws + WS_CS); float* MUR = (float*)(ws + WS_MUR);
    unsigned long long* SLOTS = (unsigned long long*)(ws + WS_SLOTS); unsigned* CNT = (unsigned*)(ws + WS_CNT);

    volatile LAS unsigned* bst = (volatile LAS unsigned*)(lds + 143360);
    if (threadIdx.x == 0) { bst[0] = 0u; bst[1] = 0u; }
    __syncthreads();
    XcdBarrier xbar; xbar.bar = (unsigned*)(ws + WS_BAR); xbar.x = 0; xbar.st = bst;
    if (a.ph_hi - a.ph_lo > 1) xbar = xcd_barrier_post((unsigned*)(ws + WS_BAR), bst);
    for (int p = a.ph_lo; p < a.ph_hi; ++p) {
      const int pkind = (p < 2 || p == NPH - 1) ? -1 : (p - 2) % NPL;
      int nrep = 1;
      if ((a.sub & 4) && (pkind == PK_IN || pkind == PK_Q || pkind == PK_FF1)) nrep = 2;
      if ((a.sub & (8 | 8192)) && pkind == PK_CG1) nrep = 2;
      if ((a.sub & 16384) && pkind == PK_G3) nrep = 2;
      if ((a.sub & 16) && pkind == PK_ATT) nrep = 2;
      if ((a.sub & 64) && p < 2) nrep = 2;
      if ((a.sub & 128) && pkind == PK_G2) nrep = 2;
      for (int rep = 0; rep < nrep; ++rep) {
        const bool dummy = rep + 1 < nrep;
        int tid; asm volatile("v_mbcnt_lo_u32_b32 %0, -1, 0\n\tv_mbcnt_hi_u32_b32 %0, -1, %0\n\tv_lshl_or_b32 %0, %1, 6, %0" : "=&v"(tid) : "s"(wave));
        const int lane = tid & 63;
        if (p == 0) {
            LAS float* scr = (LAS float*)(lds + wave * 16384);
            if (blockIdx.x == 0) { CNT[tid] = 0u; CNT[512 + tid] = 0u; CNT[1024 + tid] = 0u; }
            for (int it = gw; it < DEPTH * I_LAYER; it += NGW) {
                const int l = it / I_LAYER; int r = it % I_LAYER;
                bf16_t* WL = WT + WT_L0 + (size_t)l * WT_LSTRIDE;
                float* cspl = CSP + (size_t)l * 2 * 16 * CSN;
                if (r < I_IN) { const int kb = r / 81, nb = r % 81; const float* gg = l == 0 ? INP(2) : INP(22) + (l - 1) * D; const float* bb = l == 0 ? INP(3) : INP(23) + (l - 1) * D;
                    cvt_item_ln(INP(4) + (size_t)l * 1024 * IN_COLS, 1024, IN_COLS, 64 * kb, 32 * nb, WL + WO_IN + (size_t)(32 * nb) * 1024, scr, lane, gg, bb, cspl + kb * CSN + CS_IN + 32 * nb, cspl + (16 + kb) * CSN + CS_IN + 32 * nb); continue; } r -= I_IN;
                if (r < I_SQ) { const int kb = r / 32, nb = r % 32; cvt_item(INP(12) + (size_t)l * 1024 * 1024, 1024, 1024, 64 * kb, 32 * nb, WL + WO_MIX + (size_t)(32 * nb) * 1024, scr, lane); continue; } r -= I_SQ;
                if (r < I_SQ) { const int kb = r / 32, nb = r % 32;
                    cvt_item_ln(INP(15) + (size_t)l * 1024 * 1024, 1024, 1024, 64 * kb, 32 * nb, WL + WO_XQ + (size_t)(32 * nb) * 1024, scr, lane, INP(13) + l * D, INP(14) + l * D, cspl + kb * CSN + CS_Q + 32 * nb, cspl + (16 + kb) * CSN + CS_Q + 32 * nb); continue; } r -= I_SQ;
                if (r < I_SQ) { const int kb = r / 32, nb = r % 32; cvt_item(INP(17) + (size_t)l * 1024 * 1024, 1024, 1024, 64 * kb, 32 * nb, WL + WO_XO + (size_t)(32 * nb) * 1024, scr, lane); continue; } r -= I_SQ;
                if (r < I_XKV) { const int kb = r / 64, n0 = 32 * (r % 64);
                    bf16_t* dst = n0 < 1024 ? WT + WT_XK + (size_t)(l * 1024 + n0) * 1024 : WT + WT_XV + (size_t)(l * 1024 + n0 - 1024) * 1024;
                    cvt_item(INP(16) + (size_t)l * 1024 * 2048, 1024, 2048, 64 * kb, n0, dst, scr, lane); continue; } r -= I_XKV;
                if (r < I_FF1) { const int kb = r / 176, n0 = 32 * (r % 176);
                    const int drow = n0 < D_FF ? 256 * (n0 / 128) + n0 % 128 : 256 * ((n0 - D_FF) / 128) + 128 + (n0 - D_FF) % 128;
                    cvt_item_ln(INP(20) + (size_t)l * 1024 * 2 * D_FF, 1024, 2 * D_FF, 64 * kb, n0, WL + WO_FF1 + (size_t)drow * 1024, scr, lane, INP(18) + l * D, INP(19) + l * D, cspl + kb * CSN + CS_FF1 + drow, cspl + (16 + kb) * CSN + CS_FF1 + drow); continue; } r -= I_FF1;
                { const int kb = r / 32, nb = r % 32; cvt_item(INP(21) + (size_t)l * D_FF * 1024, D_FF, 1024, 64 * kb, 32 * nb, WL + WO_FF2 + (size_t)(32 * nb) * D_FF, scr, lane); }
            }
            for (int i = blockIdx.x * 512 + tid; i < 1024 * 1024; i += G * 512) {
                const int row = i >> 10, c = i & 1023, b = row >> 8, key = row & 255; const bf16_t v = f2bf(INP(1)[i]);
                MEMB[i] = v; MEMP[(size_t)(b * 256 + slot_of_key(key)) * 1024 + c] = v; }
            { const float* xin = INP(0);
              for (int m = gw; m < M; m += 2 * NGW) { x_row(xin + (size_t)m * D, YB + (size_t)m * D, MUR + 2 * (size_t)m, lane);
                  if (m + NGW < M) x_row(xin + (size_t)(m + NGW) * D, YB + (size_t)(m + NGW) * D, MUR + 2 * (size_t)(m + NGW), lane); } }
        } else if (p == 1) {
            for (int i = blockIdx.x * 512 + tid; i < DEPTH * 2 * CSN; i += G * 512) { const int lc = i / CSN, c = i % CSN; const float* pp = CSP + (size_t)lc * 16 * CSN + c; float s = 0.f;
#pragma unroll
                for (int kb = 0; kb < 16; ++kb) s += pp[kb * CSN];
                CS[i] = s; }
            const int half = G / 2;
            if ((int)blockIdx.x < half) { pg8::Gemm g{MEMB, WT + WT_XK, 1024, 4096, 1024}; pg8::StaticOrderT<1024, 4096> S; S.init(half, (int)blockIdx.x);
                pg8::EpiBf16 E{Kb, 4096}; pg8::gemm_phase<pg8::EpiBf16, pg8::StaticOrderT<1024, 4096>, true, true, 1024>(lds, g, S, E, tid); }
            else { pg8::Gemm g{WT + WT_XV, MEMP, 4096, 1024, 1024}; pg8::StaticOrderT<4096, 1024> S; S.init(G - half, (int)blockIdx.x - half);
                pg8::EpiBf16 E{Vt, 1024}; pg8::gemm_phase<pg8::EpiBf16, pg8::StaticOrderT<4096, 1024>, true, true, 1024>(lds, g, S, E, tid); }
        } else if (p == NPH - 1) {
            const float* gg = INP(22) + (DEPTH - 1) * D; const float* bb = INP(23) + (DEPTH - 1) * D;
            for (int m = gw; m < M; m += NGW) ln_row_f32(Y + (size_t)m * D, gg, bb, lane);
        } else {
            const int l = (p - 2) / NPL, kind = (p - 2) % NPL;
            const bf16_t* WL = WT + WT_L0 + (size_t)l * WT_LSTRIDE;
            const float* csl = CS + (size_t)l * 2 * CSN; const float* cbl = csl + CSN;
            if (kind == PK_IN) { pg8::Gemm g{YB, WL + WO_IN, M, 2560, 1024}; pg8::StaticOrderT<M, 2560> S; S.init(G, (int)blockIdx.x);
                pg8::EpiBf16LN E{PROJ, 2560, MUR, csl + CS_IN, cbl + CS_IN}; pg8::gemm_phase<pg8::EpiBf16LN, pg8::StaticOrderT<M, 2560>, true, true, 1024>(lds, g, S, E, tid);
                alow_rows(YB, WL + WO_IN + (size_t)2560 * 1024, MUR, csl + CS_IN + 2560, cbl + CS_IN + 2560, ALOW, gw, NGW, lane); }
            else if (kind == PK_CG1) {
                if ((a.sub & 1) && !(dummy && (a.sub & 8192))) conv_phase(lds, PROJ, INP(7) + l * 31 * 512, INP(8) + l * 512, INP(9) + l * 512, INP(10) + l * 512, MIXIN, G, tid);
                if ((a.sub & 2) && !(dummy && (a.sub & 8))) gla_g1_phase(lds, PROJ, ALOW, INP(5) + l * 16 * 256, INP(6) + l * 256, UPD, DEC, G, tid); }
            else if (kind == PK_G2) { gla_g2_phase(UPD, dummy ? (float*)a.out : UPD, DEC, G, tid); }
            else if (kind == PK_G3) { gla_g3_phase(lds, PROJ, ALOW, INP(5) + l * 16 * 256, INP(6) + l * 256, INP(11) + l * 128, UPD, MIXIN, G, tid); }
            else if (kind == PK_MIX || kind == PK_XO) {
                const bool mix = kind == PK_MIX;
                pg8::Gemm g{mix ? MIXIN : Qb, WL + (mix ? WO_MIX : WO_XO), M, 1024, 1024}; pg8::StaticOrderT<M, 1024> S; S.init(G, (int)blockIdx.x);
                const float* gp = mix ? (l == 0 ? INP(2) : INP(22) + (l - 1) * D) : INP(13) + l * D; const float* bp = mix ? (l == 0 ? INP(3) : INP(23) + (l - 1) * D) : INP(14) + l * D;
                pg8::EpiResLN E{(mix && l == 0) ? INP(0) : nullptr, nullptr, YB, MUR, gp, bp, SLOTS, CNT + (3 * l + (mix ? 0 : 1)) * 128, ALPHA, lds};
                pg8::gemm_phase<pg8::EpiResLN, pg8::StaticOrderT<M, 1024>, true, true, 1024>(lds, g, S, E, tid); }
            else if (kind == PK_Q) { pg8::Gemm g{YB, WL + WO_XQ, M, 1024, 1024}; pg8::StaticOrderT<M, 1024> S; S.init(G, (int)blockIdx.x);
                pg8::EpiBf16LN E{Qb, 1024, MUR, csl + CS_Q, cbl + CS_Q}; pg8::gemm_phase<pg8::EpiBf16LN, pg8::StaticOrderT<M, 1024>, true, true, 1024>(lds, g, S, E, tid); }
            else if (kind == PK_ATT) { att_phase(lds, Kb + l * 1024, Vt + (size_t)l * 1024 * 1024, Qb, dummy ? MIXIN : Qb, G, tid); }
            else if (kind == PK_FF1) { pg8::Gemm g{YB, WL + WO_FF1, M, 2 * D_FF, 1024}; pg8::StaticOrderT<M, 2 * D_FF> S; S.init(G, (int)blockIdx.x);
                pg8::EpiSwigluLN E{ACT, MUR, csl + CS_FF1, cbl + CS_FF1}; pg8::gemm_phase<pg8::EpiSwigluLN, pg8::StaticOrderT<M, 2 * D_FF>, true, true, 1024>(lds, g, S, E, tid); }
            else { pg8::Gemm g{ACT, WL + WO_FF2, M, 1024, D_FF}; pg8::StaticOrderT<M, 1024> S; S.init(G, (int)blockIdx.x);
                pg8::EpiResLN E{nullptr, l == DEPTH - 1 ? Y : nullptr, YB, MUR, INP(18) + l * D, INP(19) + l * D, SLOTS, CNT + (3 * l + 2) * 128, ALPHA, lds};
                pg8::gemm_phase<pg8::EpiResLN, pg8::StaticOrderT<M, 1024>, true, true, D_FF>(lds, g, S, E, tid); }
        }
      }
        if (p + 1 < a.ph_hi) { if (p == 0) cg::this_grid().sync(); else xcd_barrier(xbar); if (a.sub & 256) xcd_barrier(xbar); if (a.sub & 512) xcd_barrier_v<false, false>(xbar); }
    }
}

#undef INP
extern "C" void kernel_launch(void* const* d_in, const int* in_sizes, int n_in, void* d_out, int out_size, void* d_ws, size_t ws_size, hipStream_t stream) {
    if (n_in != 24 || out_size != M * D || ws_size < WS_END) { fprintf(stderr, "kernel_launch: unexpected shapes (n_in %d out %d ws %zu)\n", n_in, out_size, ws_size); return; }
    static int grid = 0;
    if (grid == 0) {
        int dev = 0, cus = 0, per_cu = 0;
        (void)hipGetDevice(&dev); (void)hipDeviceGetAttribute(&cus, hipDeviceAttributeMultiprocessorCount, dev);
        if (hipFuncSetAttribute((const void*)mega, hipFuncAttributeMaxDynamicSharedMemorySize, LDS_BYTES) != hipSuccess) { fprintf(stderr, "kernel_launch: hipFuncSetAttribute failed\n"); grid = -1; return; }
        if (hipOccupancyMaxActiveBlocksPerMultiprocessor(&per_cu, (const void*)mega, NWAVES * 64, LDS_BYTES) != hipSuccess || per_cu < 1) { fprintf(stderr, "kernel_launch: occupancy query says %d\n", per_cu); per_cu = 1; }
        (void)hipGetLastError();
        grid = cus;
    }
    if (grid < 0) return;
    Args a{};
    for (int i = 0; i < 24; ++i) a.in[i] = (const float*)d_in[i];
    a.out = (float*)d_out; a.ws = (unsigned char*)d_ws;
#if ONE_LAUNCH
    if (hipMemsetAsync((char*)d_ws + WS_BAR, 0, 16384, stream) != hipSuccess) { fprintf(stderr, "kernel_launch: memset of the barrier words failed\n"); return; }
    a.ph_lo = 0; a.ph_hi = NPH; a.sub = 3 | PROBE_MASK;
    void* kargs[] = {&a};
    hipError_t e = hipLaunchCooperativeKernel((const void*)mega, dim3(grid), dim3(NWAVES * 64), kargs, LDS_BYTES, stream);
    if (e != hipSuccess) fprintf(stderr, "kernel_launch: cooperative launch failed: %s\n", hipGetErrorString(e));
#else
    for (int p = 0; p < NPH; ++p) { a.ph_lo = p; a.ph_hi = p + 1; a.sub = 3; hipLaunchKernelGGL(mega, dim3(grid), dim3(NWAVES * 64), LDS_BYTES, stream, a); }
#endif
}
```

Measured before the change: 5.670 ms.

## Fuse conv gating into input GEMM epilogue, prefetch GLA chunks, store states as bf16

The input-projection epilogue now applies the sigmoid gate to the conv branch and writes only the gated values. To support this, the weight columns are permuted during conversion so that the a/g pairs land in the same tile. The conv phase then reads a single stream instead of two. The GLA g1/g3 phases software-prefetch the next chunk's inputs into registers and use lighter barriers, the inter-chunk state buffer is stored as bf16 in the output scratch, and the attention PV loop interleaves two heads' MFMAs. These changes cut memory traffic and latency stalls, at the cost of more register pressure and lower state precision.

```diff
diff --git a/kernel.hip b/kernel.hip
--- a/kernel.hip
+++ b/kernel.hip
@@ -207,6 +207,37 @@
 #pragma unroll
                 for (int m = 0; m < 4; ++m) { const f32x4 v0 = (acc[ai][0][m][0] - s0 * mu[ai][m]) * rs[ai][m] + b0, v1 = (acc[ai][0][m][1] - s1 * mu[ai][m]) * rs[ai][m] + b1;
                     *(u32x4*)(AL + (size_t)(row0 + ai * HALF + m * 16) * 16 + 8 * fq) = pack8(v0, v1); }
+        }
+    }
+};
+struct EpiInLN {
+    static constexpr bool PERM = true, AFTER_DRAIN = false;
+    bf16_t* O; const float* MUR; const float* cs; const float* cb; static constexpr int ldc = 2560;
+    __device__ __forceinline__ void operator()(const f32x4 (&acc)[2][2][4][2], const Unit& u, int wr, int wc, int fr, int fq) const {
+        const int row0 = u.pm * BM + wr * 64 + fr, col0 = u.pn * BM + wc * 32 + 8 * fq;
+        float mu[2][4], rs[2][4]; row_stats8(MUR, row0, mu, rs);
+        if (u.pn >= 4) {
+#pragma unroll
+            for (int bj = 0; bj < 2; ++bj) { const f32x4 s0 = *(const f32x4*)(cs + col0 + bj * HALF), s1 = *(const f32x4*)(cs + col0 + bj * HALF + 4), b0 = *(const f32x4*)(cb + col0 + bj * HALF), b1 = *(const f32x4*)(cb + col0 + bj * HALF + 4);
+#pragma unroll
+                for (int ai = 0; ai < 2; ++ai)
+#pragma unroll
+                    for (int m = 0; m < 4; ++m) { const f32x4 v0 = (acc[ai][bj][m][0] - s0 * mu[ai][m]) * rs[ai][m] + b0, v1 = (acc[ai][bj][m][1] - s1 * mu[ai][m]) * rs[ai][m] + b1;
+                        *(u32x4*)(O + (size_t)(row0 + ai * HALF + m * 16) * ldc + col0 + bj * HALF) = pack8(v0, v1); } }
+        } else {
+            const int ucol = u.pn * HALF + wc * 32 + 8 * fq;
+            const f32x4 sa0 = *(const f32x4*)(cs + col0), sa1 = *(const f32x4*)(cs + col0 + 4), ba0 = *(const f32x4*)(cb + col0), ba1 = *(const f32x4*)(cb + col0 + 4);
+            const f32x4 sg0 = *(const f32x4*)(cs + col0 + HALF), sg1 = *(const f32x4*)(cs + col0 + HALF + 4), bg0 = *(const f32x4*)(cb + col0 + HALF), bg1 = *(const f32x4*)(cb + col0 + HALF + 4);
+#pragma unroll
+            for (int ai = 0; ai < 2; ++ai)
+#pragma unroll
+                for (int m = 0; m < 4; ++m) {
+                    const f32x4 a0 = (acc[ai][0][m][0] - sa0 * mu[ai][m]) * rs[ai][m] + ba0, a1 = (acc[ai][0][m][1] - sa1 * mu[ai][m]) * rs[ai][m] + ba1;
+                    const f32x4 g0 = (acc[ai][1][m][0] - sg0 * mu[ai][m]) * rs[ai][m] + bg0, g1 = (acc[ai][1][m][1] - sg1 * mu[ai][m]) * rs[ai][m] + bg1;
+                    f32x4 u0, u1;
+#pragma unroll
+                    for (int j = 0; j < 4; ++j) { u0[j] = a0[j] * __builtin_amdgcn_rcpf(1.f + __expf(-g0[j])); u1[j] = a1[j] * __builtin_amdgcn_rcpf(1.f + __expf(-g1[j])); }
+                    *(u32x4*)(O + (size_t)(row0 + ai * HALF + m * 16) * ldc + ucol) = pack8(u0, u1); }
         }
     }
 };
@@ -670,16 +701,15 @@
         att_stage(lds, Vl + (size_t)(h * 256) * 1024 + b * 256, 1024, tid);
         __syncthreads();
 #pragma unroll
-        for (int hf = 0; hf < 2; ++hf) {
-#pragma unroll
-            for (int db = 0; db < 16; ++db) {
-                f32x4 o = (f32x4){0.f, 0.f, 0.f, 0.f};
-#pragma unroll
-                for (int t = 0; t < 8; ++t) { const bf16x8_t af = *(const LAS bf16x8_t*)(fbase + db * 8192 + (((4 * t + kg) ^ j) << 4));
-                    o = __builtin_amdgcn_mfma_f32_16x16x32_bf16(af, pf[hf][t], o, 0, 0, 0); }
-                u32x2_t w; w.x = cvtpk(o[0] * inv[hf], o[1] * inv[hf]); w.y = cvtpk(o[2] * inv[hf], o[3] * inv[hf]);
-                *(u32x2_t*)(orow + (size_t)hf * 128 * 1024 + 16 * db + 4 * kg) = w;
-            }
+        for (int db = 0; db < 16; ++db) {
+            f32x4 o0 = (f32x4){0.f, 0.f, 0.f, 0.f}, o1 = o0;
+#pragma unroll
+            for (int t = 0; t < 8; ++t) { const bf16x8_t af = *(const LAS bf16x8_t*)(fbase + db * 8192 + (((4 * t + kg) ^ j) << 4));
+                o0 = __builtin_amdgcn_mfma_f32_16x16x32_bf16(af, pf[0][t], o0, 0, 0, 0); o1 = __builtin_amdgcn_mfma_f32_16x16x32_bf16(af, pf[1][t], o1, 0, 0, 0); }
+            u32x2_t w; w.x = cvtpk(o0[0] * inv[0], o0[1] * inv[0]); w.y = cvtpk(o0[2] * inv[0], o0[3] * inv[0]);
+            *(u32x2_t*)(orow + 16 * db + 4 * kg) = w;
+            w.x = cvtpk(o1[0] * inv[1], o1[1] * inv[1]); w.y = cvtpk(o1[2] * inv[1], o1[3] * inv[1]);
+            *(u32x2_t*)(orow + (size_t)128 * 1024 + 16 * db + 4 * kg) = w;
         }
         __syncthreads();
     }
@@ -699,12 +729,9 @@
 #pragma unroll
         for (int pass = 0; pass < 8; ++pass) { const int rr = pass * 8 + wave;
             if (rr < 62) { f32x4 o0 = (f32x4){0.f, 0.f, 0.f, 0.f}, o1 = o0;
-                if (t0 - 30 + rr >= 0) { const bf16_t* pr = PROJ + (size_t)(row0 - 30 + rr) * PROJ_LD + 8 * lane;
-                    const u32x4 a = *(const u32x4*)(pr + C_CA), g = *(const u32x4*)(pr + C_CG);
-#pragma unroll
-                    for (int x = 0; x < 4; ++x) { const float a0 = __uint_as_float(a[x] << 16), a1 = __uint_as_float(a[x] & 0xffff0000u), g0 = __uint_as_float(g[x] << 16), g1 = __uint_as_float(g[x] & 0xffff0000u);
-                        const float u0 = a0 * __builtin_amdgcn_rcpf(1.f + __expf(-g0)), u1 = a1 * __builtin_amdgcn_rcpf(1.f + __expf(-g1));
-                        if (x < 2) { o0[2 * x] = u0; o0[2 * x + 1] = u1; } else { o1[2 * x - 4] = u0; o1[2 * x - 3] = u1; } } }
+                if (t0 - 30 + rr >= 0) { const u32x4 a = *(const u32x4*)(PROJ + (size_t)(row0 - 30 + rr) * PROJ_LD + 8 * lane);
+                    o0 = (f32x4){__uint_as_float(a[0] << 16), __uint_as_float(a[0] & 0xffff0000u), __uint_as_float(a[1] << 16), __uint_as_float(a[1] & 0xffff0000u)};
+                    o1 = (f32x4){__uint_as_float(a[2] << 16), __uint_as_float(a[2] & 0xffff0000u), __uint_as_float(a[3] << 16), __uint_as_float(a[3] & 0xffff0000u)}; }
                 *(LAS f32x4*)(U + rr * 512 + 8 * lane) = o0; *(LAS f32x4*)(U + rr * 512 + 8 * lane + 4) = o1; } }
         __syncthreads();
         float y[32];
@@ -739,8 +766,8 @@
 typedef float f32x16_t __attribute__((ext_vector_type(16)));
 constexpr int GP = 72;
 __device__ __forceinline__ int slot32(int c) { const int w = c & 15; return (c & ~15) + 8 * ((w >> 2) & 1) + (w & 3) + 4 * (w >> 3); }
-__device__ __forceinline__ void gla_bcum(const bf16_t* ALOW, const float* wa2, const float* ba, int row0, int h, int lane, int wave, float (&bc)[8], float (&bl)[8]) {
-    const u32x4 a0 = *(const u32x4*)(ALOW + (size_t)(row0 + lane) * 16), a1 = *(const u32x4*)(ALOW + (size_t)(row0 + lane) * 16 + 8);
+#define GLA_BAR() do { asm volatile("s_waitcnt lgkmcnt(0)" ::: "memory"); __builtin_amdgcn_s_barrier(); asm volatile("" ::: "memory"); } while (0)
+__device__ __forceinline__ void gla_bcum(const u32x4 a0, const u32x4 a1, const float* wa2, const float* ba, int h, int lane, int wave, float (&bc)[8], float (&bl)[8]) {
     float al[16];
 #pragma unroll
     for (int x = 0; x < 4; ++x) { al[2 * x] = __uint_as_float(a0[x] << 16); al[2 * x + 1] = __uint_as_float(a0[x] & 0xffff0000u); al[8 + 2 * x] = __uint_as_float(a1[x] << 16); al[8 + 2 * x + 1] = __uint_as_float(a1[x] & 0xffff0000u); }
@@ -762,26 +789,33 @@
 #pragma unroll
     for (int x = 0; x < 4; ++x) { f[2 * x] = __uint_as_float(v[x] << 16); f[2 * x + 1] = __uint_as_float(v[x] & 0xffff0000u); }
 }
+struct G1In { u32x4 a0, a1, k, v0, v1; };
+__device__ __forceinline__ G1In g1_load(const bf16_t* PROJ, const bf16_t* ALOW, int u, int lane, int wave) {
+    const int bh = u >> 7, n = u & 127, b = bh >> 2, h = bh & 3, row0 = b * SEQ + n * 64;
+    const bf16_t* pr = PROJ + (size_t)(row0 + lane) * PROJ_LD; const bf16_t* al = ALOW + (size_t)(row0 + lane) * 16;
+    G1In r; r.a0 = *(const u32x4*)al; r.a1 = *(const u32x4*)(al + 8); r.k = *(const u32x4*)(pr + C_K + h * 64 + 8 * wave);
+    r.v0 = *(const u32x4*)(pr + C_V + h * 128 + 8 * wave); r.v1 = *(const u32x4*)(pr + C_V + h * 128 + 64 + 8 * wave); return r;
+}
 __device__ __forceinline__ void gla_g1_phase(LAS unsigned char* lds, const bf16_t* PROJ, const bf16_t* ALOW, const float* wa2, const float* ba, float* UPD, float* DEC, int G, int tid) {
     LAS bf16_t* KD = (LAS bf16_t*)lds; LAS bf16_t* VT = (LAS bf16_t*)(lds + 18432);
+    const int lane = tid & 63, wave = __builtin_amdgcn_readfirstlane(tid >> 6);
+    G1In cur; if ((int)blockIdx.x < 2048) cur = g1_load(PROJ, ALOW, blockIdx.x, lane, wave);
     for (int u = blockIdx.x; u < 2048; u += G) {
-        asm volatile("" : "+v"(tid));
-        const int lane = tid & 63, wave = __builtin_amdgcn_readfirstlane(tid >> 6);
-        const int bh = u >> 7, n = u & 127, b = bh >> 2, h = bh & 3, row0 = b * SEQ + n * 64;
+        G1In nxt; if (u + G < 2048) nxt = g1_load(PROJ, ALOW, u + G, lane, wave);
+        const int bh = u >> 7, h = bh & 3;
         float bc[8], bl[8];
-        gla_bcum(ALOW, wa2, ba, row0, h, lane, wave, bc, bl);
-        const bf16_t* pr = PROJ + (size_t)(row0 + lane) * PROJ_LD;
-        float kf[8]; unpack8(*(const u32x4*)(pr + C_K + h * 64 + 8 * wave), kf);
+        gla_bcum(cur.a0, cur.a1, wa2, ba, h, lane, wave, bc, bl);
+        float kf[8]; unpack8(cur.k, kf);
 #pragma unroll
         for (int x = 0; x < 8; ++x) KD[(8 * wave + x) * GP + lane] = f2bf(kf[x] * __expf(bl[x] - bc[x]));
         if (lane == 63) {
 #pragma unroll
             for (int x = 0; x < 8; ++x) DEC[u * 64 + 8 * wave + x] = __expf(bl[x]); }
 #pragma unroll
-        for (int pc = 0; pc < 2; ++pc) { const int e0 = 64 * pc + 8 * wave; const u32x4 v = *(const u32x4*)(pr + C_V + h * 128 + e0);
+        for (int pc = 0; pc < 2; ++pc) { const int e0 = 64 * pc + 8 * wave; const u32x4 v = pc ? cur.v1 : cur.v0;
 #pragma unroll
             for (int x = 0; x < 4; ++x) { VT[(e0 + 2 * x) * GP + lane] = (bf16_t)(v[x] & 0xffffu); VT[(e0 + 2 * x + 1) * GP + lane] = (bf16_t)(v[x] >> 16); } }
-        __syncthreads();
+        GLA_BAR();
         const int eb = wave >> 1, dbk = wave & 1, i = lane & 31, kg = lane >> 5;
         f32x16_t acc;
 #pragma unroll
@@ -792,49 +826,59 @@
         float* up = UPD + ((size_t)u * 128 + 32 * eb + 4 * kg) * 64 + 32 * dbk + i;
 #pragma unroll
         for (int r = 0; r < 16; ++r) up[((r & 3) + 8 * (r >> 2)) * 64] = acc[r];
-        __syncthreads();
-    }
-}
-__device__ __forceinline__ void gla_g2_phase(float* UPD, float* SP, const float* DEC, int G, int tid) {
+        GLA_BAR();
+        cur = nxt;
+    }
+}
+__device__ __forceinline__ void gla_g2_phase(const float* UPD, bf16_t* SP, const float* DEC, int G, int tid) {
     for (int g = blockIdx.x * 512 + tid; g < 16 * 8192; g += G * 512) {
         const int bh = g >> 13, ed = g & 8191, d = g & 63;
-        const float* p = UPD + (size_t)bh * 128 * 8192 + ed; float* po = SP + (size_t)bh * 128 * 8192 + ed; const float* dc = DEC + bh * 128 * 64 + d;
+        const float* p = UPD + (size_t)bh * 128 * 8192 + ed; bf16_t* po = SP + (size_t)bh * 128 * 8192 + ed; const float* dc = DEC + bh * 128 * 64 + d;
         float S = 0.f;
         for (int n0 = 0; n0 < 128; n0 += 16) { float uu[16], dd[16];
 #pragma unroll
             for (int x = 0; x < 16; ++x) { uu[x] = p[(size_t)(n0 + x) * 8192]; dd[x] = dc[(n0 + x) * 64]; }
 #pragma unroll
-            for (int x = 0; x < 16; ++x) { po[(size_t)(n0 + x) * 8192] = S; S = dd[x] * S + uu[x]; } }
-    }
-}
-__device__ __forceinline__ void gla_g3_phase(LAS unsigned char* lds, const bf16_t* PROJ, const bf16_t* ALOW, const float* wa2, const float* ba, const float* gn, const float* UPD, bf16_t* MIXIN, int G, int tid) {
+            for (int x = 0; x < 16; ++x) { po[(size_t)(n0 + x) * 8192] = f2bf(S); S = dd[x] * S + uu[x]; } }
+    }
+}
+struct G3In { u32x4 a0, a1, q, k, v0, v1; bf16x8_t sp[4]; u32x2_t rr[4]; };
+__device__ __forceinline__ G3In g3_load(const bf16_t* PROJ, const bf16_t* ALOW, const bf16_t* SPV, int u, int lane, int wave) {
+    const int bh = u >> 7, n = u & 127, b = bh >> 2, h = bh & 3, row0 = b * SEQ + n * 64;
+    const int eb = wave >> 1, cb = wave & 1, i = lane & 31, kg = lane >> 5;
+    const bf16_t* pr = PROJ + (size_t)(row0 + lane) * PROJ_LD; const bf16_t* al = ALOW + (size_t)(row0 + lane) * 16;
+    G3In r; r.a0 = *(const u32x4*)al; r.a1 = *(const u32x4*)(al + 8); r.q = *(const u32x4*)(pr + C_Q + h * 64 + 8 * wave); r.k = *(const u32x4*)(pr + C_K + h * 64 + 8 * wave);
+    r.v0 = *(const u32x4*)(pr + C_V + h * 128 + 8 * wave); r.v1 = *(const u32x4*)(pr + C_V + h * 128 + 64 + 8 * wave);
+    const bf16_t* sp = SPV + ((size_t)u * 128 + 32 * eb + i) * 64 + 8 * kg;
+#pragma unroll
+    for (int s = 0; s < 4; ++s) r.sp[s] = *(const bf16x8_t*)(sp + 16 * s);
+    const bf16_t* rp = PROJ + (size_t)(row0 + 32 * cb + i) * PROJ_LD + C_R + h * 128 + 32 * eb + 4 * kg;
+#pragma unroll
+    for (int rg = 0; rg < 4; ++rg) r.rr[rg] = *(const u32x2_t*)(rp + 8 * rg);
+    return r;
+}
+__device__ __forceinline__ void gla_g3_phase(LAS unsigned char* lds, const bf16_t* PROJ, const bf16_t* ALOW, const float* wa2, const float* ba, const float* gn, const bf16_t* UPD, bf16_t* MIXIN, int G, int tid) {
     LAS bf16_t* KE = (LAS bf16_t*)lds; LAS bf16_t* QE = (LAS bf16_t*)(lds + 9216); LAS bf16_t* VT = (LAS bf16_t*)(lds + 18432); LAS float* RED = (LAS float*)(lds + 36864);
+    const int lane = tid & 63, wave = __builtin_amdgcn_readfirstlane(tid >> 6);
+    const int eb = wave >> 1, cb = wave & 1, i = lane & 31, kg = lane >> 5;
+    G3In cur; if ((int)blockIdx.x < 2048) cur = g3_load(PROJ, ALOW, UPD, blockIdx.x, lane, wave);
     for (int u = blockIdx.x; u < 2048; u += G) {
-        asm volatile("" : "+v"(tid));
-        const int lane = tid & 63, wave = __builtin_amdgcn_readfirstlane(tid >> 6);
+        G3In nxt; if (u + G < 2048) nxt = g3_load(PROJ, ALOW, UPD, u + G, lane, wave);
         const int bh = u >> 7, n = u & 127, b = bh >> 2, h = bh & 3, row0 = b * SEQ + n * 64;
-        const int eb = wave >> 1, cb = wave & 1, i = lane & 31, kg = lane >> 5;
         const size_t row = (size_t)(row0 + 32 * cb + i);
-        f32x4 spv[4][2]; u32x2_t rrv[4]; f32x4 g4v[4];
-        { const float* sp = UPD + ((size_t)u * 128 + 32 * eb + i) * 64 + 8 * kg;
-#pragma unroll
-          for (int s = 0; s < 4; ++s) { spv[s][0] = *(const f32x4*)(sp + 16 * s); spv[s][1] = *(const f32x4*)(sp + 16 * s + 4); }
-#pragma unroll
-          for (int rg = 0; rg < 4; ++rg) { const int e = 32 * eb + 8 * rg + 4 * kg; g4v[rg] = *(const f32x4*)(gn + e); rrv[rg] = *(const u32x2_t*)(PROJ + row * PROJ_LD + C_R + h * 128 + e); } }
         { float bc[8], bl[8];
-          gla_bcum(ALOW, wa2, ba, row0, h, lane, wave, bc, bl);
-          const bf16_t* pr = PROJ + (size_t)(row0 + lane) * PROJ_LD;
-          float qf[8], kf[8]; unpack8(*(const u32x4*)(pr + C_Q + h * 64 + 8 * wave), qf); unpack8(*(const u32x4*)(pr + C_K + h * 64 + 8 * wave), kf);
+          gla_bcum(cur.a0, cur.a1, wa2, ba, h, lane, wave, bc, bl);
+          float qf[8], kf[8]; unpack8(cur.q, qf); unpack8(cur.k, kf);
           f32x4 q0, q1, k0, k1;
 #pragma unroll
           for (int x = 0; x < 4; ++x) { q0[x] = qf[x] * 0.125f * __expf(bc[x]); q1[x] = qf[4 + x] * 0.125f * __expf(bc[4 + x]); k0[x] = kf[x] * __expf(-bc[x]); k1[x] = kf[4 + x] * __expf(-bc[4 + x]); }
           *(LAS u32x4*)(QE + lane * GP + 8 * wave) = pg8::pack8(q0, q1); *(LAS u32x4*)(KE + lane * GP + 8 * wave) = pg8::pack8(k0, k1);
           const int pcol = slot32(lane);
 #pragma unroll
-          for (int pc = 0; pc < 2; ++pc) { const int e0 = 64 * pc + 8 * wave; const u32x4 v = *(const u32x4*)(pr + C_V + h * 128 + e0);
+          for (int pc = 0; pc < 2; ++pc) { const int e0 = 64 * pc + 8 * wave; const u32x4 v = pc ? cur.v1 : cur.v0;
 #pragma unroll
               for (int x = 0; x < 4; ++x) { VT[(e0 + 2 * x) * GP + pcol] = (bf16_t)(v[x] & 0xffffu); VT[(e0 + 2 * x + 1) * GP + pcol] = (bf16_t)(v[x] >> 16); } } }
-        __syncthreads();
+        GLA_BAR();
         bf16x8_t qb[4];
 #pragma unroll
         for (int s = 0; s < 4; ++s) qb[s] = *(const LAS bf16x8_t*)(QE + (32 * cb + i) * GP + 16 * s + 8 * kg);
@@ -857,23 +901,24 @@
                 o = __builtin_amdgcn_mfma_f32_32x32x16_bf16(af, __builtin_bit_cast(bf16x8_t, w), o, 0, 0, 0); }
         }
 #pragma unroll
-        for (int s = 0; s < 4; ++s) o = __builtin_amdgcn_mfma_f32_32x32x16_bf16(__builtin_bit_cast(bf16x8_t, pg8::pack8(spv[s][0], spv[s][1])), qb[s], o, 0, 0, 0);
+        for (int s = 0; s < 4; ++s) o = __builtin_amdgcn_mfma_f32_32x32x16_bf16(cur.sp[s], qb[s], o, 0, 0, 0);
         float ss = 0.f;
 #pragma unroll
         for (int r = 0; r < 16; ++r) ss += o[r] * o[r];
         ss += __shfl_xor(ss, 32);
         if (kg == 0) RED[eb * 64 + 32 * cb + i] = ss;
-        __syncthreads();
+        GLA_BAR();
         const float tot = (RED[32 * cb + i] + RED[64 + 32 * cb + i]) + (RED[128 + 32 * cb + i] + RED[192 + 32 * cb + i]);
         const float rstd = rsqrtf(tot * (1.f / 128.f) + LN_EPS);
 #pragma unroll
         for (int rg = 0; rg < 4; ++rg) { const int e = 32 * eb + 8 * rg + 4 * kg;
-            const f32x4 g4 = g4v[rg]; const u32x2_t rr = rrv[rg];
+            const f32x4 g4 = *(const f32x4*)(gn + e); const u32x2_t rr = cur.rr[rg];
             const float r0 = __uint_as_float(rr.x << 16), r1 = __uint_as_float(rr.x & 0xffff0000u), r2 = __uint_as_float(rr.y << 16), r3 = __uint_as_float(rr.y & 0xffff0000u);
             u32x2_t w; w.x = cvtpk(o[4 * rg] * rstd * g4[0] * pg8::silu_fast(r0), o[4 * rg + 1] * rstd * g4[1] * pg8::silu_fast(r1));
             w.y = cvtpk(o[4 * rg + 2] * rstd * g4[2] * pg8::silu_fast(r2), o[4 * rg + 3] * rstd * g4[3] * pg8::silu_fast(r3));
             *(u32x2_t*)(MIXIN + row * D + 512 + h * 128 + e) = w; }
-        __syncthreads();
+        GLA_BAR();
+        cur = nxt;
     }
 }
 
@@ -915,7 +960,6 @@
       if ((a.sub & 16384) && pkind == PK_G3) nrep = 2;
       if ((a.sub & 16) && pkind == PK_ATT) nrep = 2;
       if ((a.sub & 64) && p < 2) nrep = 2;
-      if ((a.sub & 128) && pkind == PK_G2) nrep = 2;
       for (int rep = 0; rep < nrep; ++rep) {
         const bool dummy = rep + 1 < nrep;
         int tid; asm volatile("v_mbcnt_lo_u32_b32 %0, -1, 0\n\tv_mbcnt_hi_u32_b32 %0, -1, %0\n\tv_lshl_or_b32 %0, %1, 6, %0" : "=&v"(tid) : "s"(wave));
@@ -927,8 +971,9 @@
                 const int l = it / I_LAYER; int r = it % I_LAYER;
                 bf16_t* WL = WT + WT_L0 + (size_t)l * WT_LSTRIDE;
                 float* cspl = CSP + (size_t)l * 2 * 16 * CSN;
-                if (r < I_IN) { const int kb = r / 81, nb = r % 81; const float* gg = l == 0 ? INP(2) : INP(22) + (l - 1) * D; const float* bb = l == 0 ? INP(3) : INP(23) + (l - 1) * D;
-                    cvt_item_ln(INP(4) + (size_t)l * 1024 * IN_COLS, 1024, IN_COLS, 64 * kb, 32 * nb, WL + WO_IN + (size_t)(32 * nb) * 1024, scr, lane, gg, bb, cspl + kb * CSN + CS_IN + 32 * nb, cspl + (16 + kb) * CSN + CS_IN + 32 * nb); continue; } r -= I_IN;
+                if (r < I_IN) { const int kb = r / 81, n0 = 32 * (r % 81); const float* gg = l == 0 ? INP(2) : INP(22) + (l - 1) * D; const float* bb = l == 0 ? INP(3) : INP(23) + (l - 1) * D;
+                    const int drow = n0 < 512 ? 256 * (n0 / 128) + n0 % 128 : n0 < 1024 ? 256 * ((n0 - 512) / 128) + 128 + (n0 - 512) % 128 : n0;
+                    cvt_item_ln(INP(4) + (size_t)l * 1024 * IN_COLS, 1024, IN_COLS, 64 * kb, n0, WL + WO_IN + (size_t)drow * 1024, scr, lane, gg, bb, cspl + kb * CSN + CS_IN + drow, cspl + (16 + kb) * CSN + CS_IN + drow); continue; } r -= I_IN;
                 if (r < I_SQ) { const int kb = r / 32, nb = r % 32; cvt_item(INP(12) + (size_t)l * 1024 * 1024, 1024, 1024, 64 * kb, 32 * nb, WL + WO_MIX + (size_t)(32 * nb) * 1024, scr, lane); continue; } r -= I_SQ;
                 if (r < I_SQ) { const int kb = r / 32, nb = r % 32;
                     cvt_item_ln(INP(15) + (size_t)l * 1024 * 1024, 1024, 1024, 64 * kb, 32 * nb, WL + WO_XQ + (size_t)(32 * nb) * 1024, scr, lane, INP(13) + l * D, INP(14) + l * D, cspl + kb * CSN + CS_Q + 32 * nb, cspl + (16 + kb) * CSN + CS_Q + 32 * nb); continue; } r -= I_SQ;
@@ -965,13 +1010,13 @@
             const bf16_t* WL = WT + WT_L0 + (size_t)l * WT_LSTRIDE;
             const float* csl = CS + (size_t)l * 2 * CSN; const float* cbl = csl + CSN;
             if (kind == PK_IN) { pg8::Gemm g{YB, WL + WO_IN, M, 2560, 1024}; pg8::StaticOrderT<M, 2560> S; S.init(G, (int)blockIdx.x);
-                pg8::EpiBf16LN E{PROJ, 2560, MUR, csl + CS_IN, cbl + CS_IN}; pg8::gemm_phase<pg8::EpiBf16LN, pg8::StaticOrderT<M, 2560>, true, true, 1024>(lds, g, S, E, tid);
+                pg8::EpiInLN E{PROJ, MUR, csl + CS_IN, cbl + CS_IN}; pg8::gemm_phase<pg8::EpiInLN, pg8::StaticOrderT<M, 2560>, true, true, 1024>(lds, g, S, E, tid);
                 alow_rows(YB, WL + WO_IN + (size_t)2560 * 1024, MUR, csl + CS_IN + 2560, cbl + CS_IN + 2560, ALOW, gw, NGW, lane); }
             else if (kind == PK_CG1) {
                 if ((a.sub & 1) && !(dummy && (a.sub & 8192))) conv_phase(lds, PROJ, INP(7) + l * 31 * 512, INP(8) + l * 512, INP(9) + l * 512, INP(10) + l * 512, MIXIN, G, tid);
                 if ((a.sub & 2) && !(dummy && (a.sub & 8))) gla_g1_phase(lds, PROJ, ALOW, INP(5) + l * 16 * 256, INP(6) + l * 256, UPD, DEC, G, tid); }
-            else if (kind == PK_G2) { gla_g2_phase(UPD, dummy ? (float*)a.out : UPD, DEC, G, tid); }
-            else if (kind == PK_G3) { gla_g3_phase(lds, PROJ, ALOW, INP(5) + l * 16 * 256, INP(6) + l * 256, INP(11) + l * 128, UPD, MIXIN, G, tid); }
+            else if (kind == PK_G2) { gla_g2_phase(UPD, (bf16_t*)a.out, DEC, G, tid); }
+            else if (kind == PK_G3) { gla_g3_phase(lds, PROJ, ALOW, INP(5) + l * 16 * 256, INP(6) + l * 256, INP(11) + l * 128, (const bf16_t*)a.out, MIXIN, G, tid); }
             else if (kind == PK_MIX || kind == PK_XO) {
                 const bool mix = kind == PK_MIX;
                 pg8::Gemm g{mix ? MIXIN : Qb, WL + (mix ? WO_MIX : WO_XO), M, 1024, 1024}; pg8::StaticOrderT<M, 1024> S; S.init(G, (int)blockIdx.x);
```

New measurement: 5.550 ms. 1.02x faster.
